# Kernel optimization log

Measured on AMD Instinct MI355X. Metric: run time of the kernel, lower is better.

Reference implementation:

```python
"""Hybrid diffusion / flow-matching backbone layer over latent tokens with a context prefix.

One trunk layer (DEPTH of them) with parallel head groups (Hymba-style):
  adaLN-modulated RMSNorm -> ONE combined input projection whose columns are split between
  (A) bidirectional multi-scale retention (RetNet, chunkwise-recurrent form) and
  (B) multi-head latent attention (DeepSeek-V3 MLA: low-rank q / kv, decoupled rotary key),
  head-group outputs concatenated -> ONE output projection -> gated residual;
  adaLN-modulated RMSNorm -> squared-ReLU MLP -> gated residual; final RMSNorm.
Context tokens share all layer weights, are modulated by c_ctx instead of c and read only
context; latent tokens read all context tokens and all latent tokens.

Inputs:  x (BATCH, SEQ, D_MODEL), c (BATCH, D_MODEL), ctx (BATCH, CTX_LEN, D_MODEL),
         c_ctx (D_MODEL,), per-layer weights stacked on a leading DEPTH axis.
Output:  latent stream (BATCH, SEQ, D_MODEL).
"""
import math
import jax, jax.numpy as jnp
from jax import lax
import numpy as np

D_MODEL = 1024
BATCH = 16
SEQ = 2048
DEPTH = 1

CTX_LEN = 256
GRID_W = 64
RET_HEADS = 4
RET_DK = 64
RET_DV = 128
RET_CHUNK = 128
MLA_HEADS = 4
MLA_NOPE = 128
MLA_ROPE = 64
MLA_V = 128
Q_LORA = 384
KV_LORA = 256
D_MIX = RET_HEADS * RET_DV + MLA_HEADS * MLA_V
D_FF = 4 * D_MODEL
ROPE_BASE = 10000.0
Q_BLOCK = 128
EPS = 1e-6
IN_SPLITS = (RET_HEADS * RET_DK, RET_HEADS * RET_DK, RET_HEADS * RET_DV, RET_HEADS * RET_DV,
             Q_LORA, KV_LORA, MLA_ROPE)
IN_COLS = sum(IN_SPLITS)
SPLIT_POINTS = tuple(int(v) for v in np.cumsum(IN_SPLITS)[:-1])


def rms_norm(x, g):
    x32 = x.astype(jnp.float32)
    y = x32 * lax.rsqrt(jnp.mean(x32 * x32, axis=-1, keepdims=True) + EPS)
    return (y * g.astype(jnp.float32)).astype(x.dtype)


def modulate(h, shift, scale):
    return h * (1 + scale) + shift


def axial_rope_tables(rows, dim):
    """2-D axial rotary tables: first dim/4 rotation pairs follow the row, next dim/4 the column."""
    row = jnp.repeat(jnp.arange(rows, dtype=jnp.float32), GRID_W)
    col = jnp.tile(jnp.arange(GRID_W, dtype=jnp.float32), rows)
    n_freq = dim // 4
    freq = ROPE_BASE ** (-jnp.arange(n_freq, dtype=jnp.float32) / n_freq)
    ang = jnp.concatenate([row[:, None] * freq, col[:, None] * freq], axis=-1)
    return jnp.cos(ang)[:, None, :], jnp.sin(ang)[:, None, :]


def apply_rope(x, cos, sin):
    half = x.shape[-1] // 2
    x1, x2 = x[..., :half], x[..., half:]
    return jnp.concatenate([x1 * cos - x2 * sin, x2 * cos + x1 * sin], axis=-1).astype(x.dtype)


def retention_chunked(q, k, v, log_gamma, s0):
    """Chunkwise-recurrent retention, one direction.
    S_t = gamma S_{t-1} + k_t^T v_t (starting from s0), o_t = q_t S_t.
    q, k: (B, L, H, dk); v: (B, L, H, dv); log_gamma: (H,); s0: (B, H, dk, dv)."""
    B, L, H, dk = q.shape
    dv = v.shape[-1]
    n = L // RET_CHUNK
    qc = q.reshape(B, n, RET_CHUNK, H, dk)
    kc = k.reshape(B, n, RET_CHUNK, H, dk)
    vc = v.reshape(B, n, RET_CHUNK, H, dv)
    pos = jnp.arange(RET_CHUNK, dtype=jnp.float32)
    diff = pos[:, None] - pos[None, :]
    dec = jnp.where(diff >= 0, jnp.exp(log_gamma[:, None, None] * jnp.maximum(diff, 0.0)), 0.0)
    scores = jnp.einsum('bnihd,bnjhd->bnhij', qc, kc) * dec
    o_intra = jnp.einsum('bnhij,bnjhe->bnihe', scores, vc)
    w_k = jnp.exp(log_gamma[:, None] * (RET_CHUNK - 1 - pos)[None, :])
    kv = jnp.einsum('bnjhd,hj,bnjhe->bnhde', kc, w_k, vc).astype(jnp.float32)
    chunk_decay = jnp.exp(log_gamma * RET_CHUNK)[:, None, None]

    def step(s, kv_n):
        return chunk_decay * s + kv_n, s

    _, s_prev = lax.scan(step, s0.astype(jnp.float32), jnp.moveaxis(kv, 1, 0))
    w_q = jnp.exp(log_gamma[:, None] * (pos + 1.0)[None, :])
    o_cross = jnp.einsum('bnihd,hi,nbhde->bnihe', qc, w_q, s_prev)
    return (o_intra + o_cross).reshape(B, L, H, dv)


def retention_final_state(k, v, log_gamma):
    """State after scanning a whole sequence from zero: sum_j gamma^(L-1-j) k_j^T v_j."""
    L = k.shape[1]
    w = jnp.exp(log_gamma[:, None] * (L - 1 - jnp.arange(L, dtype=jnp.float32))[None, :])
    return jnp.einsum('blhd,hl,blhe->bhde', k, w, v).astype(jnp.float32)


def retention_mix(q, k, v, gate, lg_f, lg_b, g_ret, s_f, s_b):
    """Bidirectional retention: forward scan + backward scan (own decays, own start states),
    summed, per-head GroupNorm, swish output gate. Returns (B, L, H*dv)."""
    B, L, H, dv = v.shape
    o_f = retention_chunked(q, k, v, lg_f, s_f)
    o_b = retention_chunked(q[:, ::-1], k[:, ::-1], v[:, ::-1], lg_b, s_b)[:, ::-1]
    o = (o_f + o_b).astype(jnp.float32)
    mu = jnp.mean(o, axis=-1, keepdims=True)
    var = jnp.mean(jnp.square(o - mu), axis=-1, keepdims=True)
    o = (o - mu) * lax.rsqrt(var + EPS) * g_ret.astype(jnp.float32).reshape(H, dv)
    return (o.reshape(B, L, H * dv) * jax.nn.silu(gate.astype(jnp.float32))).astype(gate.dtype)


def attend(q, k, v):
    s = jnp.einsum('bqhd,bkhd->bhqk', q, k).astype(jnp.float32) * (1.0 / math.sqrt(q.shape[-1]))
    p = jax.nn.softmax(s, axis=-1)
    return jnp.einsum('bhqk,bkhe->bqhe', p.astype(v.dtype), v)


def blocked_attention(q, k, v):
    """Dense bidirectional attention swept over 128-query blocks."""
    B, L, H, d = q.shape
    qb = q.reshape(B, L // Q_BLOCK, Q_BLOCK, H, d).swapaxes(0, 1)
    out = lax.map(lambda qi: attend(qi, k, v), qb)
    return out.swapaxes(0, 1).reshape(B, L, H, v.shape[-1])


def head_group_inputs(h, w_in, g_q, w_uq, g_kv, w_ukv):
    """Single combined input projection, then each head group's own transforms."""
    B, L, _ = h.shape
    r_q, r_k, r_v, r_g, c_q, c_kv, k_pe = jnp.split(h @ w_in, SPLIT_POINTS, axis=-1)
    r_q = r_q.reshape(B, L, RET_HEADS, RET_DK)
    r_k = r_k.reshape(B, L, RET_HEADS, RET_DK) * (RET_DK ** -0.5)
    r_v = r_v.reshape(B, L, RET_HEADS, RET_DV)
    q = (rms_norm(c_q, g_q) @ w_uq).reshape(B, L, MLA_HEADS, MLA_NOPE + MLA_ROPE)
    kv = (rms_norm(c_kv, g_kv) @ w_ukv).reshape(B, L, MLA_HEADS, MLA_NOPE + MLA_V)
    q_nope, q_pe = q[..., :MLA_NOPE], q[..., MLA_NOPE:]
    k_nope, m_v = kv[..., :MLA_NOPE], kv[..., MLA_NOPE:]
    k_pe = k_pe[:, :, None, :]
    return r_q, r_k, r_v, r_g, q_nope, q_pe, k_nope, k_pe, m_v


def mla_qk(q_nope, q_pe, k_nope, k_pe):
    q = jnp.concatenate([q_nope, q_pe], axis=-1)
    k = jnp.concatenate([k_nope, jnp.broadcast_to(k_pe, k_nope.shape[:-1] + (MLA_ROPE,))], axis=-1)
    return q, k


def sq_relu_mlp(h, w1, w2):
    return jnp.square(jax.nn.relu(h @ w1)) @ w2


def setup_inputs(seed: int = 0) -> dict:
    key = jax.random.key(seed)
    ks = jax.random.split(key, 24)
    f32 = jnp.float32

    def nrm(k, shape, scale):
        return jax.random.normal(k, shape, f32) * scale

    base_logit = jnp.log(2.0 ** (5.0 + jnp.arange(RET_HEADS, dtype=f32)) - 1.0)
    return {
        "x": nrm(ks[0], (BATCH, SEQ, D_MODEL), 1.0),
        "c": nrm(ks[1], (BATCH, D_MODEL), 1.0),
        "ctx": nrm(ks[2], (BATCH, CTX_LEN, D_MODEL), 1.0),
        "c_ctx": nrm(ks[3], (D_MODEL,), 1.0),
        "w_ada": nrm(ks[4], (DEPTH, D_MODEL, 6 * D_MODEL), 0.5 * D_MODEL ** -0.5),
        "b_ada": nrm(ks[5], (DEPTH, 6 * D_MODEL), 0.01),
        "g_attn": 1.0 + nrm(ks[6], (DEPTH, D_MODEL), 0.05),
        "g_ffn": 1.0 + nrm(ks[7], (DEPTH, D_MODEL), 0.05),
        "w_in": nrm(ks[8], (DEPTH, D_MODEL, IN_COLS), D_MODEL ** -0.5),
        "ret_decay_fwd": base_logit + nrm(ks[9], (DEPTH, RET_HEADS), 0.1),
        "ret_decay_bwd": base_logit + nrm(ks[10], (DEPTH, RET_HEADS), 0.1),
        "g_ret": 1.0 + nrm(ks[11], (DEPTH, RET_HEADS * RET_DV), 0.05),
        "g_q_lora": 1.0 + nrm(ks[12], (DEPTH, Q_LORA), 0.05),
        "w_uq": nrm(ks[13], (DEPTH, Q_LORA, MLA_HEADS * (MLA_NOPE + MLA_ROPE)), Q_LORA ** -0.5),
        "g_kv_lora": 1.0 + nrm(ks[14], (DEPTH, KV_LORA), 0.05),
        "w_ukv": nrm(ks[15], (DEPTH, KV_LORA, MLA_HEADS * (MLA_NOPE + MLA_V)), KV_LORA ** -0.5),
        "w_out": nrm(ks[16], (DEPTH, D_MIX, D_MODEL), D_MIX ** -0.5),
        "w_ff1": nrm(ks[17], (DEPTH, D_MODEL, D_FF), D_MODEL ** -0.5),
        "w_ff2": nrm(ks[18], (DEPTH, D_FF, D_MODEL), D_FF ** -0.5),
        "g_final": 1.0 + nrm(ks[19], (D_MODEL,), 0.05),
    }


def reference(x, c, ctx, c_ctx, w_ada, b_ada, g_attn, g_ffn, w_in, ret_decay_fwd, ret_decay_bwd,
              g_ret, g_q_lora, w_uq, g_kv_lora, w_ukv, w_out, w_ff1, w_ff2, g_final):
    B, L, _ = x.shape
    rows = L // GRID_W
    cos, sin = axial_rope_tables(rows, RET_DK)
    for l in range(DEPTH):
        mod = jax.nn.silu(c) @ w_ada[l] + b_ada[l]
        mod_c = jax.nn.silu(c_ctx) @ w_ada[l] + b_ada[l]
        sh_a, sc_a, gt_a, sh_f, sc_f, gt_f = [m[:, None, :] for m in jnp.split(mod, 6, axis=-1)]
        csh_a, csc_a, cgt_a, csh_f, csc_f, cgt_f = jnp.split(mod_c, 6, axis=-1)

        h = modulate(rms_norm(x, g_attn[l]), sh_a, sc_a)
        hc = modulate(rms_norm(ctx, g_attn[l]), csh_a, csc_a)
        rq, rk, rv, rg, qn, qp, kn, kp, mv = head_group_inputs(h, w_in[l], g_q_lora[l], w_uq[l],
                                                                g_kv_lora[l], w_ukv[l])
        rqc, rkc, rvc, rgc, qnc, qpc, knc, kpc, mvc = head_group_inputs(hc, w_in[l], g_q_lora[l], w_uq[l],
                                                                        g_kv_lora[l], w_ukv[l])
        rq, rk = apply_rope(rq, cos, sin), apply_rope(rk, cos, sin)
        qp, kp = apply_rope(qp, cos, sin), apply_rope(kp, cos, sin)

        lg_f = jax.nn.log_sigmoid(ret_decay_fwd[l].astype(jnp.float32))
        lg_b = jax.nn.log_sigmoid(ret_decay_bwd[l].astype(jnp.float32))
        s_f = retention_final_state(rkc, rvc, lg_f)
        s_b = retention_final_state(rkc[:, ::-1], rvc[:, ::-1], lg_b)
        y_ret = retention_mix(rq, rk, rv, rg, lg_f, lg_b, g_ret[l], s_f, s_b)

        q_m, k_m = mla_qk(qn, qp, kn, kp)
        q_mc, k_mc = mla_qk(qnc, qpc, knc, kpc)
        y_mla = blocked_attention(q_m, jnp.concatenate([k_mc, k_m], axis=1),
                                  jnp.concatenate([mvc, mv], axis=1)).reshape(B, L, MLA_HEADS * MLA_V)

        x_mid = x + gt_a * (jnp.concatenate([y_ret, y_mla], axis=-1) @ w_out[l])

        if l + 1 < DEPTH:
            zero_state = jnp.zeros((B, RET_HEADS, RET_DK, RET_DV), jnp.float32)
            y_ret_c = retention_mix(rqc, rkc, rvc, rgc, lg_f, lg_b, g_ret[l], zero_state, zero_state)
            y_mla_c = attend(q_mc, k_mc, mvc).reshape(B, CTX_LEN, MLA_HEADS * MLA_V)
            ctx = ctx + cgt_a * (jnp.concatenate([y_ret_c, y_mla_c], axis=-1) @ w_out[l])
            ctx = ctx + cgt_f * sq_relu_mlp(modulate(rms_norm(ctx, g_ffn[l]), csh_f, csc_f),
                                            w_ff1[l], w_ff2[l])

        x = x_mid + gt_f * sq_relu_mlp(modulate(rms_norm(x_mid, g_ffn[l]), sh_f, sc_f),
                                       w_ff1[l], w_ff2[l])
    return rms_norm(x, g_final)
```

## Files before the change

kernel.hip:

```cpp
#include <hip/hip_runtime.h>
#include <hip/hip_bf16.h>
#include <hip/hip_cooperative_groups.h>
#include <cstdio>
#include <cstdint>
namespace cg = cooperative_groups;

constexpr int DM = 1024, NB = 16, SEQ = 2048, CTXL = 256, TOK = SEQ + CTXL, MALL = NB * TOK, MLAT = NB * SEQ;
constexpr int NIN = 2240, NINP = 2304, DFF = 4096, QL = 384, KVL = 256, NQ = 768, NKV = 1024;
constexpr float EPS = 1e-6f;
constexpr int C_RQ = 0, C_RK = 256, C_RV = 512, C_RG = 1024, C_CQ = 1536, C_CKV = 1920, C_KPE = 2176;
constexpr size_t MiB = 1u << 20;
constexpr size_t WS_MOD = 0, WS_ROPE = MiB / 2, WS_WIN = 1 * MiB, WS_WUQ = 6 * MiB, WS_WUKV = 7 * MiB, WS_WOUT = 8 * MiB, WS_W1 = 10 * MiB, WS_W2 = 18 * MiB;
constexpr size_t WS_SSQ = 26 * MiB, WS_ST = 34 * MiB, WS_HN = 66 * MiB, WS_P = 138 * MiB, WS_Q = 300 * MiB, WS_KV = 354 * MiB, WS_CTL = 426 * MiB, CTL_BYTES = 16384, WS_END = 427 * MiB;
constexpr size_t WS_HID = WS_P;
static_assert(WS_P + (size_t)MALL * NINP * 2 <= WS_Q && WS_Q + (size_t)MALL * NQ * 2 <= WS_KV && WS_KV + (size_t)MALL * NKV * 2 <= WS_CTL && WS_HID + (size_t)MLAT * DFF * 2 <= WS_CTL, "ws map");
static_assert(WS_HN + (size_t)MALL * DM * 2 <= WS_P && WS_ST + (size_t)NB * 4 * 16 * 128 * 128 * 2 <= WS_HN && WS_SSQ + (size_t)MALL * 24 * 4 <= WS_ST, "ws map 2");
constexpr int LDS_BYTES = 147456;

#ifndef ATT_SDEPTH
#define ATT_SDEPTH 1
#endif
#ifndef ATT_NQREG
#define ATT_NQREG 12
#endif
namespace pg8 {
#define PG8_LAS __attribute__((address_space(3)))
typedef unsigned short bf16_t;
typedef short bf16x8 __attribute__((ext_vector_type(8)));
typedef float f32x4 __attribute__((ext_vector_type(4)));
typedef unsigned u32x4 __attribute__((ext_vector_type(4)));
constexpr int BM = 256, BK = 64, HALF = 128, HTB = HALF * BK * 2  , STAGE_BYTES = 8 * HTB, NXCD = 8, WGM = 8;

__host__ __device__ __forceinline__ int lds_byte(int r, int c) { const int st = (r >> 4) * 2 + (c >> 5), rr = r & 15, cc = c & 31, ob = rr * 64 + cc * 2; return st * 1024 + (ob ^ (((ob >> 9) & 1) << 5)); }
__host__ __device__ __forceinline__ void stage_rc(int b, int& R, int& C) { const int st = b / 1024, sb = b % 1024, swz = sb ^ (((sb >> 9) & 1) << 5); R = (st >> 1) * 16 + swz / 64; C = (st & 1) * 32 + (swz % 64) / 2; }
__host__ __device__ __forceinline__ int perm32(int rho) { const int n = rho >> 4, i = rho & 15; return 8 * (i >> 2) + 4 * n + (i & 3); }

struct Unit { int pm, pn; };
struct Gemm { const bf16_t* A; const bf16_t* Bt; int M, N, K, lda; };

struct StaticOrder {
    int nM, nN, nwg, G, c;
    __host__ __device__ void init(int M, int N, int G_, int c_) { nM = M / BM; nN = N / BM; nwg = nM * nN; G = G_; c = c_; }
    __host__ __device__ bool next(int i, Unit& u) const {
        const long L = (long)i * G + c; if (L >= nwg) return false;
        int wgid = (int)L; { const int q = nwg / NXCD, r = nwg % NXCD, xcd = wgid % NXCD, off = wgid / NXCD; wgid = (xcd < r ? xcd * (q + 1) : r * (q + 1) + (xcd - r) * q) + off; }
        const int nig = WGM * nN, gid = wgid / nig, fm = gid * WGM, gsz = (nM - fm) < WGM ? (nM - fm) : WGM;
        u.pm = fm + ((wgid % nig) % gsz); u.pn = (wgid % nig) / gsz; return true;
    }
    __device__ __forceinline__ void a_ready(const Unit&) const {}
    __device__ __forceinline__ void done(const Unit&) const {}
};

__device__ __forceinline__ unsigned cvt_pk_bf16(float lo, float hi) { unsigned r; asm volatile("v_cvt_pk_bf16_f32 %0, %1, %2" : "=v"(r) : "v"(lo), "v"(hi)); return r; }
typedef float f32x2 __attribute__((ext_vector_type(2)));
__device__ __forceinline__ void store8(bf16_t* p, const f32x4 v0, const f32x4 v1) {
    u32x4 w; w.x = cvt_pk_bf16(v0[0], v0[1]); w.y = cvt_pk_bf16(v0[2], v0[3]); w.z = cvt_pk_bf16(v1[0], v1[1]); w.w = cvt_pk_bf16(v1[2], v1[3]); *(u32x4*)p = w;
}
__device__ __forceinline__ void rope8(f32x4& v0, f32x4& v1, const float* cs) {
    const f32x4 a = *(const f32x4*)cs, b = *(const f32x4*)(cs + 4); f32x4 o0, o1;
    o0[0] = v0[0] * a[0] - v0[1] * a[1]; o0[1] = v0[1] * a[0] + v0[0] * a[1]; o0[2] = v0[2] * a[2] - v0[3] * a[3]; o0[3] = v0[3] * a[2] + v0[2] * a[3];
    o1[0] = v1[0] * b[0] - v1[1] * b[1]; o1[1] = v1[1] * b[0] + v1[0] * b[1]; o1[2] = v1[2] * b[2] - v1[3] * b[3]; o1[3] = v1[3] * b[2] + v1[2] * b[3];
    v0 = o0; v1 = o1;
}
__device__ __forceinline__ float dot4(const f32x4 a) { return (a[0] * a[0] + a[1] * a[1]) + (a[2] * a[2] + a[3] * a[3]); }
struct EpiInProj {
    static constexpr bool PERM = true, AFTER_DRAIN = false;
    bf16_t* P; float* ssq; const float* rope;
    __device__ __forceinline__ void operator()(const f32x4 (&acc)[2][2][4][2], const Unit& u, int wr, int wc, int fr, int fq) const {
        const int pmw = u.pm % 9; const bool latent = pmw != 0;
        const int trow0 = (pmw - 1) * 256 + wr * 64 + fr, row0 = u.pm * BM + wr * 64 + fr;
#pragma unroll
        for (int bj = 0; bj < 2; ++bj) {
            const int seg = u.pn * 2 + bj, col0 = u.pn * BM + bj * HALF + wc * 32 + 8 * fq;
            int kind;
            if (seg < 2) kind = 1; else if (seg < 4) kind = 2; else if (seg < 12) kind = 0; else if (seg < 17) kind = 3; else kind = (wc < 2) ? 1 : 4;
            if (kind != 4) {
                const float sc = (kind == 2) ? 0.125f : 1.f; const bool dorope = latent && (kind == 1 || kind == 2);
                const int i0 = (col0 & 63) >> 1, slot = (u.pn - 6) * 8 + bj * 4 + wc;
#pragma unroll
                for (int ai = 0; ai < 2; ++ai)
#pragma unroll
                    for (int m = 0; m < 4; ++m) {
                        f32x4 v0 = acc[ai][bj][m][0] * sc, v1 = acc[ai][bj][m][1] * sc; const int roff = ai * HALF + m * 16;
                        if (dorope) rope8(v0, v1, rope + ((size_t)(trow0 + roff) * 32 + i0) * 2);
                        if (kind == 3) { float s = dot4(v0) + dot4(v1); s += __shfl_xor(s, 16); s += __shfl_xor(s, 32); if (fq == 0) ssq[(size_t)(row0 + roff) * 24 + slot] = s; }
                        store8(P + (size_t)(row0 + roff) * NINP + col0, v0, v1);
                    }
            }
        }
    }
};
struct EpiUpQ {
    static constexpr bool PERM = true, AFTER_DRAIN = false;
    bf16_t* Q;
    __device__ __forceinline__ void operator()(const f32x4 (&acc)[2][2][4][2], const Unit& u, int wr, int wc, int fr, int fq) const {
        const int row0 = u.pm * BM + wr * 64 + fr;
#pragma unroll
        for (int bj = 0; bj < 2; ++bj) {
            const int col0 = u.pn * BM + bj * HALF + wc * 32 + 8 * fq;
#pragma unroll
            for (int ai = 0; ai < 2; ++ai)
#pragma unroll
                for (int m = 0; m < 4; ++m) store8(Q + (size_t)(row0 + ai * HALF + m * 16) * NQ + col0, acc[ai][bj][m][0], acc[ai][bj][m][1]);
        }
    }
};
struct EpiUpKV {
    static constexpr bool PERM = true, AFTER_DRAIN = false;
    bf16_t* KV; const float* ssq;
    __device__ __forceinline__ void operator()(const f32x4 (&acc)[2][2][4][2], const Unit& u, int wr, int wc, int fr, int fq) const {
        const int row0 = u.pm * BM + wr * 64 + fr;
#pragma unroll
        for (int ai = 0; ai < 2; ++ai)
#pragma unroll
            for (int m = 0; m < 4; ++m) { const int roff = ai * HALF + m * 16;
                const float* s = ssq + (size_t)(row0 + roff) * 24 + 12; const f32x4 a = *(const f32x4*)s, b = *(const f32x4*)(s + 4);
                const float t = ((a[0] + a[1]) + (a[2] + a[3])) + ((b[0] + b[1]) + (b[2] + b[3])); const float rs = rsqrtf(t * (1.f / KVL) + EPS);
#pragma unroll
                for (int bj = 0; bj < 2; ++bj) { const int col0 = u.pn * BM + bj * HALF + wc * 32 + 8 * fq;
                    store8(KV + (size_t)(row0 + roff) * NKV + col0, acc[ai][bj][m][0] * rs, acc[ai][bj][m][1] * rs); }
                asm volatile("" ::: "memory"); }
    }
};
struct EpiGateRes {
    static constexpr bool PERM = true, AFTER_DRAIN = false;
    const float* base; float* out; const float* gate;
    __device__ __forceinline__ void operator()(const f32x4 (&acc)[2][2][4][2], const Unit& u, int wr, int wc, int fr, int fq) const {
        const int row0 = u.pm * BM + wr * 64 + fr, b = u.pm >> 3;
#pragma unroll
        for (int bj = 0; bj < 2; ++bj) {
            const int col0 = u.pn * BM + bj * HALF + wc * 32 + 8 * fq;
            const f32x4 g0 = *(const f32x4*)(gate + (size_t)b * 6144 + col0), g1 = *(const f32x4*)(gate + (size_t)b * 6144 + col0 + 4);
#pragma unroll
            for (int ai = 0; ai < 2; ++ai)
#pragma unroll
                for (int m = 0; m < 4; ++m) { const size_t off = (size_t)(row0 + ai * HALF + m * 16) * DM + col0;
                    const f32x4 x0 = *(const f32x4*)(base + off), x1 = *(const f32x4*)(base + off + 4);
                    *(f32x4*)(out + off) = x0 + g0 * acc[ai][bj][m][0]; *(f32x4*)(out + off + 4) = x1 + g1 * acc[ai][bj][m][1]; }
        }
    }
};
struct EpiRelu2 {
    static constexpr bool PERM = true, AFTER_DRAIN = false;
    bf16_t* H;
    __device__ __forceinline__ void operator()(const f32x4 (&acc)[2][2][4][2], const Unit& u, int wr, int wc, int fr, int fq) const {
        const int row0 = u.pm * BM + wr * 64 + fr;
#pragma unroll
        for (int bj = 0; bj < 2; ++bj) {
            const int col0 = u.pn * BM + bj * HALF + wc * 32 + 8 * fq;
#pragma unroll
            for (int ai = 0; ai < 2; ++ai)
#pragma unroll
                for (int m = 0; m < 4; ++m) { f32x4 v0 = acc[ai][bj][m][0], v1 = acc[ai][bj][m][1];
#pragma unroll
                    for (int e = 0; e < 4; ++e) { const float a = fmaxf(v0[e], 0.f), c = fmaxf(v1[e], 0.f); v0[e] = a * a; v1[e] = c * c; }
                    store8(H + (size_t)(row0 + ai * HALF + m * 16) * DFF + col0, v0, v1); }
        }
    }
};
template <class Epi, class Sched, bool ALIGN_EPI = false, bool SP2 = false>
__device__ __forceinline__ void gemm_phase(PG8_LAS unsigned char* lds, const Gemm g, const Sched& S, const Epi& E) {
    int tid_ = threadIdx.x; asm volatile("" : "+v"(tid_));
    const int tid = tid_, wid = __builtin_amdgcn_readfirstlane(tid >> 6), lane = tid & 63, wr = wid >> 2, wc = wid & 3, fr = lane & 15, fq = lane >> 4;
    const int K = g.K, nt = K / BK;
    unsigned voffA[2], voffB[2];
#pragma unroll
    for (int i = 0; i < 2; ++i) { int R, C; stage_rc(tid * 16 + i * 8192, R, C); const int Rb = Epi::PERM ? ((R & ~31) + perm32(R & 31)) : R;
        voffA[i] = (unsigned)(R * g.lda + C) * 2u; voffB[i] = (unsigned)(Rb * K + C) * 2u; }
    const size_t kstep = (size_t)(BK * 2);
    const size_t hstepA = (size_t)HALF * g.lda * 2, hstepB = (size_t)HALF * K * 2;
    const size_t tstepA = 2 * hstepA, tstepB = 2 * hstepB;
    const unsigned ldsw = (unsigned)wid * 1024u;
    const int aoff = lds_byte(wr * 64 + fr, fq * 8), boff = lds_byte(wc * 32 + fr, fq * 8);
#define PG8_SA(b, h) (((b) * 2 + (h)) * HTB)
#define PG8_SB(b, h) ((4 + (b) * 2 + (h)) * HTB)
#define PG8_STAGE(bufoff, gbase, voff) do { _Pragma("unroll") for (int _i = 0; _i < 2; ++_i) \
        __builtin_amdgcn_global_load_lds((const unsigned*)((const char*)(gbase) + (voff)[_i]), (PG8_LAS unsigned*)(lds + (bufoff) + ldsw + _i * 8192), 16, 0, 0); } while (0)
#define PG8_LDA(dst, b, h) do { _Pragma("unroll") for (int m = 0; m < 4; ++m) _Pragma("unroll") for (int k = 0; k < 2; ++k) dst[m][k] = *(const PG8_LAS bf16x8*)(lds + PG8_SA(b, h) + aoff + m * 2048 + k * 1024); } while (0)
#define PG8_LDB(dst, b, h) do { _Pragma("unroll") for (int n = 0; n < 2; ++n) _Pragma("unroll") for (int k = 0; k < 2; ++k) dst[n][k] = *(const PG8_LAS bf16x8*)(lds + PG8_SB(b, h) + boff + n * 2048 + k * 1024); } while (0)
#define PG8_MMA(ai, bj, At, Bt) do { __builtin_amdgcn_s_setprio(1); _Pragma("unroll") for (int m = 0; m < 4; ++m) _Pragma("unroll") for (int n = 0; n < 2; ++n) _Pragma("unroll") for (int k = 0; k < 2; ++k) \
        acc[ai][bj][m][n] = __builtin_amdgcn_mfma_f32_16x16x32_bf16(Bt[n][k], At[m][k], acc[ai][bj][m][n], 0, 0, 0); __builtin_amdgcn_s_setprio(0); } while (0)
#define PG8_WAIT_V(n) asm volatile("s_waitcnt vmcnt(" #n ")" ::: "memory")
#define PG8_WAIT_L(n) asm volatile("s_waitcnt lgkmcnt(" #n ")" ::: "memory")
#define PG8_BAR __builtin_amdgcn_s_barrier()
#define PG8_SCHED __builtin_amdgcn_sched_barrier(0)
    Unit cur, nxt; int ui = 0;
    if (!S.next(0, cur)) return;
    f32x4 acc[2][2][4][2];
#pragma unroll
    for (int a = 0; a < 2; ++a)
#pragma unroll
        for (int b = 0; b < 2; ++b)
#pragma unroll
            for (int m = 0; m < 4; ++m)
#pragma unroll
                for (int n = 0; n < 2; ++n) acc[a][b][m][n] = (f32x4){0.f, 0.f, 0.f, 0.f};
    bf16x8 At[4][2], B0[2][2], B1[2][2];
    const char* cA = (const char*)g.A + (size_t)cur.pm * tstepA; const char* cB = (const char*)g.Bt + (size_t)cur.pn * tstepB;
    S.a_ready(cur);
    if constexpr (SP2) {
        PG8_STAGE(PG8_SB(0, 0), cB, voffB); PG8_STAGE(PG8_SB(0, 1), cB + hstepB, voffB); PG8_STAGE(PG8_SA(0, 0), cA, voffA); PG8_STAGE(PG8_SA(0, 1), cA + hstepA, voffA);
        if (wr == 1) PG8_BAR;
        PG8_WAIT_V(2); PG8_BAR;
        PG8_STAGE(PG8_SB(1, 0), cB + kstep, voffB); PG8_STAGE(PG8_SA(1, 0), cA + kstep, voffA); PG8_STAGE(PG8_SB(1, 1), cB + hstepB + kstep, voffB);
        PG8_WAIT_V(6); PG8_BAR;
    } else {
        PG8_STAGE(PG8_SB(0, 0), cB, voffB); PG8_STAGE(PG8_SA(0, 0), cA, voffA); PG8_STAGE(PG8_SB(0, 1), cB + hstepB, voffB); PG8_STAGE(PG8_SA(0, 1), cA + hstepA, voffA);
        if (wr == 1) PG8_BAR;
        PG8_WAIT_V(4); PG8_BAR;
        PG8_STAGE(PG8_SB(1, 0), cB + kstep, voffB); PG8_STAGE(PG8_SA(1, 0), cA + kstep, voffA); PG8_STAGE(PG8_SB(1, 1), cB + hstepB + kstep, voffB);
        PG8_WAIT_V(6); PG8_BAR;
    }
    for (;;) {
        const bool has_next = S.next(ui + 1, nxt);
        const char* nA = has_next ? (const char*)g.A + (size_t)nxt.pm * tstepA : cA; const char* nB = has_next ? (const char*)g.Bt + (size_t)nxt.pn * tstepB : cB;
#pragma nounroll
        for (int t = 0; t < nt; t += 2) {
            const bool last = (t == nt - 2);
            const char* a1 = cA + (size_t)(t + 1) * kstep;
            const char* a2 = last ? nA : cA + (size_t)(t + 2) * kstep; const char* b2 = last ? nB : cB + (size_t)(t + 2) * kstep;
            const char* a3 = a2 + kstep; const char* b3 = b2 + kstep;
            if (last && has_next) S.a_ready(nxt);
            if constexpr (SP2) {
            PG8_LDB(B0, 0, 0); PG8_LDB(B1, 0, 1); PG8_SCHED; PG8_LDA(At, 0, 0); PG8_STAGE(PG8_SA(1, 1), a1 + hstepA, voffA);
            PG8_WAIT_V(8); PG8_WAIT_L(0); PG8_BAR; PG8_MMA(0, 0, At, B0); PG8_MMA(0, 1, At, B1); PG8_BAR; PG8_SCHED;
            PG8_LDA(At, 0, 1); PG8_STAGE(PG8_SB(0, 0), b2, voffB); PG8_STAGE(PG8_SB(0, 1), b2 + hstepB, voffB); PG8_STAGE(PG8_SA(0, 0), a2, voffA);
            PG8_WAIT_V(8); PG8_WAIT_L(0); PG8_BAR; PG8_MMA(1, 0, At, B0); PG8_MMA(1, 1, At, B1); PG8_BAR; PG8_SCHED;
            PG8_LDB(B0, 1, 0); PG8_LDB(B1, 1, 1); PG8_SCHED; PG8_LDA(At, 1, 0); PG8_STAGE(PG8_SA(0, 1), a2 + hstepA, voffA);
            PG8_WAIT_V(8); PG8_WAIT_L(0); PG8_BAR; PG8_MMA(0, 0, At, B0); PG8_MMA(0, 1, At, B1); PG8_BAR; PG8_SCHED;
            PG8_LDA(At, 1, 1); PG8_STAGE(PG8_SB(1, 0), b3, voffB); PG8_STAGE(PG8_SB(1, 1), b3 + hstepB, voffB); PG8_STAGE(PG8_SA(1, 0), a3, voffA);
            PG8_WAIT_V(8); PG8_WAIT_L(0); PG8_BAR; PG8_MMA(1, 0, At, B0); PG8_MMA(1, 1, At, B1); PG8_BAR; PG8_SCHED;
            } else {
            PG8_LDB(B0, 0, 0); PG8_SCHED; PG8_LDA(At, 0, 0); PG8_STAGE(PG8_SA(1, 1), a1 + hstepA, voffA);
            PG8_WAIT_L(8); PG8_BAR; PG8_WAIT_L(0); PG8_MMA(0, 0, At, B0); PG8_BAR; PG8_SCHED;
            PG8_LDB(B1, 0, 1); PG8_STAGE(PG8_SB(0, 0), b2, voffB);
            PG8_BAR; PG8_WAIT_L(0); PG8_MMA(0, 1, At, B1); PG8_BAR;
            PG8_LDA(At, 0, 1); PG8_STAGE(PG8_SA(0, 0), a2, voffA);
            PG8_BAR; PG8_WAIT_L(0); PG8_MMA(1, 0, At, B0); PG8_BAR; PG8_SCHED;
            PG8_STAGE(PG8_SB(0, 1), b2 + hstepB, voffB);
            PG8_WAIT_V(6); PG8_BAR; PG8_MMA(1, 1, At, B1); PG8_BAR;
            PG8_LDB(B0, 1, 0); PG8_SCHED; PG8_LDA(At, 1, 0); PG8_STAGE(PG8_SA(0, 1), a2 + hstepA, voffA);
            PG8_WAIT_L(8); PG8_BAR; PG8_WAIT_L(0); PG8_MMA(0, 0, At, B0); PG8_BAR; PG8_SCHED;
            PG8_LDB(B1, 1, 1); PG8_STAGE(PG8_SB(1, 0), b3, voffB);
            PG8_BAR; PG8_WAIT_L(0); PG8_MMA(0, 1, At, B1); PG8_BAR;
            PG8_LDA(At, 1, 1); PG8_STAGE(PG8_SA(1, 0), a3, voffA);
            PG8_BAR; PG8_WAIT_L(0); PG8_MMA(1, 0, At, B0); PG8_BAR; PG8_SCHED;
            PG8_STAGE(PG8_SB(1, 1), b3 + hstepB, voffB);
            PG8_WAIT_V(6); PG8_BAR; PG8_MMA(1, 1, At, B1); PG8_BAR;
            }
        }
        if constexpr (ALIGN_EPI) { if (wr == 0) PG8_BAR; }
        if constexpr (!Epi::AFTER_DRAIN) { E(acc, cur, wr, wc, fr, fq); S.done(cur); }
        if (!has_next) break;
#pragma unroll
        for (int a = 0; a < 2; ++a)
#pragma unroll
            for (int b = 0; b < 2; ++b)
#pragma unroll
                for (int m = 0; m < 4; ++m)
#pragma unroll
                    for (int n = 0; n < 2; ++n) acc[a][b][m][n] = (f32x4){0.f, 0.f, 0.f, 0.f};
        cur = nxt; cA = nA; cB = nB; ++ui;
        if constexpr (ALIGN_EPI) { if (wr == 1) PG8_BAR; }
    }
    PG8_WAIT_V(0);
    if constexpr (!ALIGN_EPI) { if (wr == 0) PG8_BAR; }
    PG8_BAR;
    if constexpr (Epi::AFTER_DRAIN) { E.fused(acc, cur, wr, wc, fr, fq, lds, wid, lane); S.done(cur); }
#undef PG8_SA
#undef PG8_SB
#undef PG8_STAGE
#undef PG8_LDA
#undef PG8_LDB
#undef PG8_MMA
#undef PG8_WAIT_V
#undef PG8_WAIT_L
#undef PG8_BAR
#undef PG8_SCHED
}
}
namespace att {
using bf16 = __hip_bfloat16;
using bf16x8 = __attribute__((ext_vector_type(8))) short;
using s16x4  = __attribute__((ext_vector_type(4))) short;
using f32x16 = __attribute__((ext_vector_type(16))) float;
using u32x4  = __attribute__((ext_vector_type(4))) unsigned;
using f32x4  = __attribute__((ext_vector_type(4))) float;
constexpr int NW = 8, QBLK = 32, KVBLK = 64;
constexpr float SCALE = 0.07216878364870323f;
constexpr float THR = 8.f;
constexpr int SDEPTH = ATT_SDEPTH;
constexpr int SHM_V = 16384, SHM_K = 24576;
constexpr int LDQ = NQ, LDK = NKV, LDP = NINP, LDO = DM;
constexpr int SHM_ATTN = 2 * SHM_V + 2 * SHM_K + NW * 64 * 4;
#define KSWZ(row, colB) ((row) * 384 + ((colB) ^ (((row) & 7) << 4)))
#define SBAR() __builtin_amdgcn_sched_barrier(0)
__device__ __forceinline__ int crow(int r, int hi) { return (r & 3) + 8 * (r >> 2) + 4 * hi; }
__device__ __forceinline__ unsigned cvtpk(float lo, float hi) { unsigned r; asm volatile("v_cvt_pk_bf16_f32 %0, %1, %2" : "=v"(r) : "v"(lo), "v"(hi)); return r; }
__device__ __forceinline__ float bf2f(short s) { return __uint_as_float(((unsigned)(unsigned short)s) << 16); }
__device__ __forceinline__ bf16x8 ld8(const bf16* p) { return *reinterpret_cast<const bf16x8*>(p); }
__device__ __forceinline__ bf16x8 scale8(bf16x8 v, float s) {
  u32x4 w = {cvtpk(bf2f(v[0]) * s, bf2f(v[1]) * s), cvtpk(bf2f(v[2]) * s, bf2f(v[3]) * s), cvtpk(bf2f(v[4]) * s, bf2f(v[5]) * s), cvtpk(bf2f(v[6]) * s, bf2f(v[7]) * s)};
  return *reinterpret_cast<bf16x8*>(&w);
}

__device__ __forceinline__ void partialSM(f32x16& p0, f32x16& p1, float& m_reg, float& mn, float& alpha) {
  constexpr float C = SCALE * 1.4426950408889634f;
  float pmax = p0[0]; for (int r = 1; r < 16; ++r) pmax = fmaxf(pmax, p0[r]); for (int r = 0; r < 16; ++r) pmax = fmaxf(pmax, p1[r]);
  { auto rr = __builtin_amdgcn_permlane32_swap(__float_as_uint(pmax), __float_as_uint(pmax), false, false);
    pmax = fmaxf(__uint_as_float(rr[0]), __uint_as_float(rr[1])); }
  if (__builtin_expect(__all(pmax - m_reg <= THR / SCALE), 1)) { mn = m_reg; alpha = 1.f; }
  else { mn = fmaxf(m_reg, pmax); alpha = __builtin_amdgcn_exp2f((m_reg - mn) * C); m_reg = mn; }
  float mnC = -mn * C;
  for (int r = 0; r < 16; ++r) p0[r] = fmaf(p0[r], C, mnC); for (int r = 0; r < 16; ++r) p1[r] = fmaf(p1[r], C, mnC);
  for (int r = 0; r < 16; ++r) p0[r] = __builtin_amdgcn_exp2f(p0[r]);
}
#define PK4(P, BASE, OUT) do { unsigned a0 = cvtpk(P[BASE + 0], P[BASE + 1]), a1 = cvtpk(P[BASE + 2], P[BASE + 3]);   \
    unsigned b0 = cvtpk(P[BASE + 4], P[BASE + 5]), b1 = cvtpk(P[BASE + 6], P[BASE + 7]);                              \
    auto r0 = __builtin_amdgcn_permlane32_swap(a0, b0, false, false); auto r1 = __builtin_amdgcn_permlane32_swap(a1, b1, false, false); \
    u32x4 w = {r0[0], r1[0], r0[1], r1[1]}; OUT = *reinterpret_cast<bf16x8*>(&w); } while (0)
__device__ __forceinline__ void finishSM(f32x16& p0, f32x16& p1, float alpha, float& l_reg, bf16x8& pa0, bf16x8& pa1, bf16x8& pa2, bf16x8& pa3) {
  for (int r = 0; r < 16; ++r) p1[r] = __builtin_amdgcn_exp2f(p1[r]);
  float ps = 0; for (int r = 0; r < 16; ++r) ps += p0[r]; for (int r = 0; r < 16; ++r) ps += p1[r];
  { auto rr = __builtin_amdgcn_permlane32_swap(__float_as_uint(ps), __float_as_uint(ps), false, false);
    ps = __uint_as_float(rr[0]) + __uint_as_float(rr[1]); }
  l_reg = l_reg * alpha + ps;
  PK4(p0, 0, pa0); PK4(p0, 8, pa1); PK4(p1, 0, pa2); PK4(p1, 8, pa3);
}
__device__ __forceinline__ void qkt(f32x16& p0, f32x16& p1, const bf16* Ks, const bf16x8* qr, int r32, int hi) {
  p0 = f32x16{}; p1 = f32x16{};
#pragma unroll
  for (int d0 = 0; d0 < 12; ++d0) { int cb = (d0 * 16 + hi * 8) * 2;
    bf16x8 b0 = *reinterpret_cast<const bf16x8*>((const char*)Ks + KSWZ(r32, cb));
    bf16x8 b1 = *reinterpret_cast<const bf16x8*>((const char*)Ks + KSWZ(32 + r32, cb));
    p0 = __builtin_amdgcn_mfma_f32_32x32x16_bf16(b0, qr[d0], p0, 0, 0, 0);
    p1 = __builtin_amdgcn_mfma_f32_32x32x16_bf16(b1, qr[d0], p1, 0, 0, 0); }
}
__device__ __forceinline__ int v_st(int k, int c) { const int kk = (k & ~0xC) | ((k & 4) << 1) | ((k & 8) >> 1); return ((kk >> 3) * 4 + (c >> 5)) * 512 + ((kk & 7) * 32 + (c & 31)) * 2; }
__device__ __forceinline__ int v_rd_base(int lane) { return ((lane & 3) << 3) | (((lane >> 2) & 3) << 6) | (((lane >> 4) & 1) << 5) | (((lane >> 5) & 1) << 8); }
constexpr int v_rd_off(int d0, int ks, int half) { return d0 * 512 + ks * 4096 + half * 2048; }
template <int OFF> __device__ __forceinline__ s16x4 tr_read(int vb) {
  s16x4 r; asm volatile("ds_read_b64_tr_b16 %0, %1 offset:%2" : "=&v"(r) : "v"(vb), "i"(OFF) : "memory"); return r;
}
#define PKF(L, H) (bf16x8){L[0], L[1], L[2], L[3], H[0], H[1], H[2], H[3]}
template <int D0> __device__ __forceinline__ void pv_one(f32x16& od, int vb, bf16x8 pa0, bf16x8 pa1, bf16x8 pa2, bf16x8 pa3) {
  const s16x4 l0 = tr_read<v_rd_off(D0, 0, 0)>(vb), h0 = tr_read<v_rd_off(D0, 0, 1)>(vb), l1 = tr_read<v_rd_off(D0, 1, 0)>(vb), h1 = tr_read<v_rd_off(D0, 1, 1)>(vb);
  const s16x4 l2 = tr_read<v_rd_off(D0, 2, 0)>(vb), h2 = tr_read<v_rd_off(D0, 2, 1)>(vb), l3 = tr_read<v_rd_off(D0, 3, 0)>(vb), h3 = tr_read<v_rd_off(D0, 3, 1)>(vb);
  asm volatile("s_waitcnt lgkmcnt(0)" ::: "memory"); SBAR();
  od = __builtin_amdgcn_mfma_f32_32x32x16_bf16(pa0, PKF(l0, h0), od, 0, 0, 0);
  od = __builtin_amdgcn_mfma_f32_32x32x16_bf16(pa1, PKF(l1, h1), od, 0, 0, 0);
  od = __builtin_amdgcn_mfma_f32_32x32x16_bf16(pa2, PKF(l2, h2), od, 0, 0, 0);
  od = __builtin_amdgcn_mfma_f32_32x32x16_bf16(pa3, PKF(l3, h3), od, 0, 0, 0);
}
__device__ __forceinline__ void pv_d0(f32x16* o, int vb, bf16x8 pa0, bf16x8 pa1, bf16x8 pa2, bf16x8 pa3) {
  pv_one<0>(o[0], vb, pa0, pa1, pa2, pa3); pv_one<1>(o[1], vb, pa0, pa1, pa2, pa3); pv_one<2>(o[2], vb, pa0, pa1, pa2, pa3); pv_one<3>(o[3], vb, pa0, pa1, pa2, pa3);
}
__device__ __forceinline__ void attn_body(const bf16* __restrict__ Qb, const bf16* __restrict__ Kh, const bf16* __restrict__ Vh, const bf16* __restrict__ Pe,
                                          bf16* __restrict__ Ob, const float* __restrict__ ropeq, const float* __restrict__ ssqq, int seq, char* lds) {
  int tid_ = threadIdx.x; asm volatile("" : "+v"(tid_));
  const int tid = tid_, wid = tid >> 6, lane = tid & 63, r32 = lane & 31, hi = lane >> 5;
  bf16* V_lds = (bf16*)lds; bf16* K_lds = (bf16*)(lds + 2 * SHM_V);
  float* ws = (float*)(lds + 2 * SHM_V + 2 * SHM_K) + wid * 64; float* li_l = ws; float* al_l = ws + 32;
  float m_reg = -1e30f, l_reg = 0; f32x16 o[4] = {}; bf16x8 qr[12];
  const bf16* Qw = Qb + (long)(wid * QBLK + r32) * LDQ + hi * 8;
  float qrs; { const float* s = ssqq + (long)(wid * QBLK + r32) * 24; const f32x4 a = *(const f32x4*)s, b = *(const f32x4*)(s + 4), c = *(const f32x4*)(s + 8);
    qrs = rsqrtf((((a[0] + a[1]) + (a[2] + a[3])) + ((b[0] + b[1]) + (b[2] + b[3])) + ((c[0] + c[1]) + (c[2] + c[3]))) * (1.f / QL) + EPS); }
#pragma unroll
  for (int d0 = 0; d0 < 8; ++d0) qr[d0] = scale8(ld8(Qw + d0 * 16), qrs);
  { const float* rp = ropeq + ((long)(wid * QBLK + r32) * 32 + hi * 4) * 2;
#pragma unroll
    for (int d0 = 0; d0 < 4; ++d0) { const bf16x8 raw = ld8(Qw + (8 + d0) * 16); const f32x4 ca = *(const f32x4*)(rp + d0 * 16), cb_ = *(const f32x4*)(rp + d0 * 16 + 4);
      const float x0 = bf2f(raw[0]) * qrs, x1 = bf2f(raw[1]) * qrs, x2 = bf2f(raw[2]) * qrs, x3 = bf2f(raw[3]) * qrs, x4 = bf2f(raw[4]) * qrs, x5 = bf2f(raw[5]) * qrs, x6 = bf2f(raw[6]) * qrs, x7 = bf2f(raw[7]) * qrs;
      u32x4 w = {cvtpk(x0 * ca[0] - x1 * ca[1], x1 * ca[0] + x0 * ca[1]), cvtpk(x2 * ca[2] - x3 * ca[3], x3 * ca[2] + x2 * ca[3]),
                 cvtpk(x4 * cb_[0] - x5 * cb_[1], x5 * cb_[0] + x4 * cb_[1]), cvtpk(x6 * cb_[2] - x7 * cb_[3], x7 * cb_[2] + x6 * cb_[3])};
      qr[8 + d0] = *reinterpret_cast<bf16x8*>(&w); } }
  const int sr = tid >> 4, sc = (tid & 15) * 8, vst0 = v_st(sr, sc), vst1 = v_st(32 + sr, sc);
  const int pr = tid >> 3, pc = (tid & 7) * 8;
  const int vb0 = (int)(uintptr_t)V_lds + v_rd_base(lane);
  bf16x8 vs0, vs1, ks0, ks1, kp;
#define SLOAD(k0) do { vs0 = ld8(&Vh[(long)((k0) + sr) * LDK + sc]); vs1 = ld8(&Vh[(long)((k0) + 32 + sr) * LDK + sc]); \
    ks0 = ld8(&Kh[(long)((k0) + sr) * LDK + sc]); ks1 = ld8(&Kh[(long)((k0) + 32 + sr) * LDK + sc]); kp = ld8(&Pe[(long)((k0) + pr) * LDP + pc]); } while (0)
#define SWRITE(b) do { *(bf16x8*)((char*)V_lds + (b) * SHM_V + vst0) = vs0; *(bf16x8*)((char*)V_lds + (b) * SHM_V + vst1) = vs1; const int kc = sc * 2; \
    *(bf16x8*)((char*)K_lds + (b) * SHM_K + KSWZ(sr, kc)) = ks0; *(bf16x8*)((char*)K_lds + (b) * SHM_K + KSWZ(32 + sr, kc)) = ks1;                  \
    *(bf16x8*)((char*)K_lds + (b) * SHM_K + KSWZ(pr, 256 + pc * 2)) = kp; } while (0)
#define RESC(a) do { if (__any((a) < 1.f)) { if (hi == 0) al_l[r32] = (a); asm volatile("s_waitcnt lgkmcnt(0)" ::: "memory"); \
    for (int d = 0; d < 4; ++d) for (int r = 0; r < 16; ++r) o[d][r] *= al_l[crow(r, hi)]; } } while (0)
  const int NT = seq / KVBLK;
  SLOAD(0); asm volatile("s_waitcnt vmcnt(0)" ::: "memory"); SWRITE(0); SLOAD(KVBLK); __syncthreads();
  for (int j = 0; j < NT; ++j) {
    const int bs = j & 1;
    f32x16 p0, p1; float mn, al; bf16x8 pa0, pa1, pa2, pa3;
    qkt(p0, p1, (const bf16*)((const char*)K_lds + bs * SHM_K), qr, r32, hi);
    partialSM(p0, p1, m_reg, mn, al);
    RESC(al);
    finishSM(p0, p1, al, l_reg, pa0, pa1, pa2, pa3); SBAR();
    pv_d0(o, vb0 + bs * SHM_V, pa0, pa1, pa2, pa3);
    if (j + 1 < NT) { SWRITE(bs ^ 1); if (j + 2 < NT) SLOAD((j + 2) * KVBLK); }
    __syncthreads();
  }
  if (hi == 0) li_l[r32] = l_reg; asm volatile("s_waitcnt lgkmcnt(0)" ::: "memory");
  float rli[16];
#pragma unroll
  for (int r = 0; r < 16; ++r) rli[r] = __builtin_amdgcn_rcpf(li_l[crow(r, hi)]);
  bf16* Ow = Ob + (long)(wid * QBLK) * LDO;
#pragma unroll
  for (int r = 0; r < 16; ++r) { int orow = crow(r, hi);
    for (int d0 = 0; d0 < 4; ++d0) Ow[(long)orow * LDO + d0 * 32 + r32] = __float2bfloat16(o[d0][r] * rli[r]); }
#undef SLOAD
#undef SWRITE
#undef RESC
}

__device__ __forceinline__ void ret_states(int item, const bf16* __restrict__ P, bf16* __restrict__ St, const float* dec_f, const float* dec_b, char* lds) {
  int tid_ = threadIdx.x; asm volatile("" : "+v"(tid_));
  const int tid = tid_, wid = tid >> 6, lane = tid & 63, r32 = lane & 31, hi = lane >> 5;
  const int b = item >> 3, h = (item >> 1) & 3, dir = item & 1;
  const float dl = (dir ? dec_b : dec_f)[h];
  const float l2 = -log1pf(expf(-dl)) * 1.4426950408889634f;
  const float decay128 = exp2f(l2 * 128.f);
  char* Kimg = lds; char* Vimg = lds + 32768;
  const int db = wid & 1, vbk = wid >> 1;
  f32x16 acc = {};
  bf16x8 kreg[2], vreg[4]; int koff[2], voff[4]; float kw[2];
#pragma unroll
  for (int q = 0; q < 2; ++q) { const int c = tid + 512 * q, row = c >> 3, col = (c & 7) * 8; koff[q] = (row >> 6) * 16384 + v_st(row & 63, col); kw[q] = exp2f(l2 * (float)(dir ? row : 127 - row)); }
#pragma unroll
  for (int q = 0; q < 4; ++q) { const int c = tid + 512 * q, row = c >> 4, col = (c & 15) * 8; voff[q] = (row >> 6) * 16384 + v_st(row & 63, col); }
  const int ka = (int)(uintptr_t)Kimg + v_rd_base(lane) + db * 512, va = (int)(uintptr_t)Vimg + v_rd_base(lane) + vbk * 512;
#define R1_ROWBASE(s) (b * TOK + (dir == 0 ? ((s) < 2 ? (s) * 128 : 256 + ((s) - 2) * 128) : ((s) < 2 ? (1 - (s)) * 128 : 256 + (17 - (s)) * 128)))
#define R1_LOAD(s) do { const long rb = R1_ROWBASE(s); \
    _Pragma("unroll") for (int q = 0; q < 2; ++q) { const int c = tid + 512 * q; kreg[q] = ld8(P + (rb + (c >> 3)) * LDP + C_RK + h * 64 + (c & 7) * 8); } \
    _Pragma("unroll") for (int q = 0; q < 4; ++q) { const int c = tid + 512 * q; vreg[q] = ld8(P + (rb + (c >> 4)) * LDP + C_RV + h * 128 + (c & 15) * 8); } } while (0)
#define R1_STORE(n) do { bf16* dst = St + ((long)((b * 4 + h) * 16 + (n)) * 128 + dir * 64 + db * 32) * 128 + vbk * 32 + r32; \
    _Pragma("unroll") for (int r = 0; r < 16; ++r) dst[crow(r, hi) * 128] = __float2bfloat16(acc[r]); } while (0)
  R1_LOAD(0);
  for (int s = 0; s < 17; ++s) {
#pragma unroll
    for (int q = 0; q < 2; ++q) *(bf16x8*)(Kimg + koff[q]) = scale8(kreg[q], kw[q]);
#pragma unroll
    for (int q = 0; q < 4; ++q) *(bf16x8*)(Vimg + voff[q]) = vreg[q];
    __syncthreads();
    if (s + 1 < 17) R1_LOAD(s + 1);
    if (s >= 2) { const int n = dir == 0 ? s - 2 : 17 - s; R1_STORE(n); }
#pragma unroll
    for (int r = 0; r < 16; ++r) acc[r] *= decay128;
#define R1_STEP(KT, KS) do { const s16x4 al = tr_read<(KT) * 16384 + v_rd_off(0, KS, 0)>(ka), ah = tr_read<(KT) * 16384 + v_rd_off(0, KS, 1)>(ka); \
      const s16x4 bl = tr_read<(KT) * 16384 + v_rd_off(0, KS, 0)>(va), bh = tr_read<(KT) * 16384 + v_rd_off(0, KS, 1)>(va); \
      asm volatile("s_waitcnt lgkmcnt(0)" ::: "memory"); SBAR(); \
      acc = __builtin_amdgcn_mfma_f32_32x32x16_bf16(PKF(al, ah), PKF(bl, bh), acc, 0, 0, 0); } while (0)
    R1_STEP(0, 0); R1_STEP(0, 1); R1_STEP(0, 2); R1_STEP(0, 3); R1_STEP(1, 0); R1_STEP(1, 1); R1_STEP(1, 2); R1_STEP(1, 3);
    __syncthreads();
  }
  { const int n = dir == 0 ? 15 : 0; R1_STORE(n); }
#undef R1_STEP
#undef R1_LOAD
#undef R1_STORE
#undef R1_ROWBASE
}
template <int DV2> __device__ __forceinline__ void pv_two(f32x16* o, int vb, bf16x8 pa0, bf16x8 pa1, bf16x8 pa2, bf16x8 pa3) {
  pv_one<0>(o[0], vb, pa0, pa1, pa2, pa3); pv_one<1>(o[1], vb, pa0, pa1, pa2, pa3);
}
__device__ __forceinline__ void ret_chunk(int b, int h, int n, const bf16* __restrict__ P, const bf16* __restrict__ St, const float* __restrict__ g_ret,
                                          float l2f, float l2b, bf16* __restrict__ Y, char* lds) {
  int tid_ = threadIdx.x; asm volatile("" : "+v"(tid_));
  const int tid = tid_, wid = tid >> 6, lane = tid & 63, r32 = lane & 31, hi = lane >> 5, wq = wid & 3, dvh = wid >> 2;
  char* Kt = lds; char* Vimg = lds + 16384; char* Simg = lds + 49152; float* Ot = (float*)lds;
  const long rowbase = (long)b * TOK + 256 + n * 128;
  bf16x8 qr[4];
  { const bf16* qp = P + (rowbase + 32 * wq + r32) * LDP + C_RQ + h * 64 + hi * 8;
#pragma unroll
    for (int d0 = 0; d0 < 4; ++d0) qr[d0] = ld8(qp + d0 * 16); }
#define KS128(row, colB) ((row) * 128 + ((colB) ^ (((row) & 7) << 4)))
  { bf16x8 kreg[2], vreg[4], sreg[4];
#pragma unroll
    for (int q = 0; q < 2; ++q) { const int c = tid + 512 * q; kreg[q] = ld8(P + (rowbase + (c >> 3)) * LDP + C_RK + h * 64 + (c & 7) * 8); }
#pragma unroll
    for (int q = 0; q < 4; ++q) { const int c = tid + 512 * q; vreg[q] = ld8(P + (rowbase + (c >> 4)) * LDP + C_RV + h * 128 + (c & 15) * 8);
      sreg[q] = ld8(St + ((long)((b * 4 + h) * 16 + n) * 128 + (c >> 4)) * 128 + (c & 15) * 8); }
#pragma unroll
    for (int q = 0; q < 2; ++q) { const int c = tid + 512 * q, row = c >> 3, col = (c & 7) * 8; *(bf16x8*)(Kt + KS128(row, col * 2)) = kreg[q]; }
#pragma unroll
    for (int q = 0; q < 4; ++q) { const int c = tid + 512 * q, row = c >> 4, col = (c & 15) * 8, off = (row >> 6) * 16384 + v_st(row & 63, col);
      *(bf16x8*)(Vimg + off) = vreg[q]; *(bf16x8*)(Simg + off) = sreg[q]; } }
  __syncthreads();
  f32x16 o[2] = {};
  const int i = 32 * wq + r32;
  const int vb = (int)(uintptr_t)Vimg + v_rd_base(lane) + dvh * 1024, sb = (int)(uintptr_t)Simg + v_rd_base(lane) + dvh * 1024;
#pragma nounroll
  for (int kt = 0; kt < 2; ++kt) {
    f32x16 p0 = {}, p1 = {};
#pragma unroll
    for (int d0 = 0; d0 < 4; ++d0) { const int cb = (d0 * 16 + hi * 8) * 2;
      const bf16x8 b0 = *reinterpret_cast<const bf16x8*>(Kt + KS128(64 * kt + r32, cb)), b1 = *reinterpret_cast<const bf16x8*>(Kt + KS128(64 * kt + 32 + r32, cb));
      p0 = __builtin_amdgcn_mfma_f32_32x32x16_bf16(b0, qr[d0], p0, 0, 0, 0); p1 = __builtin_amdgcn_mfma_f32_32x32x16_bf16(b1, qr[d0], p1, 0, 0, 0); }
#pragma unroll
    for (int r = 0; r < 16; ++r) { const int d0_ = i - (64 * kt + crow(r, hi)), d1_ = d0_ - 32;
      const float a0 = d0_ > 0 ? l2f * (float)d0_ : l2b * (float)(-d0_), a1 = d1_ > 0 ? l2f * (float)d1_ : l2b * (float)(-d1_);
      const float m0 = __builtin_amdgcn_exp2f(a0) * (d0_ == 0 ? 2.f : 1.f), m1 = __builtin_amdgcn_exp2f(a1) * (d1_ == 0 ? 2.f : 1.f);
      p0[r] *= m0; p1[r] *= m1; }
    bf16x8 pa0, pa1, pa2, pa3; PK4(p0, 0, pa0); PK4(p0, 8, pa1); PK4(p1, 0, pa2); PK4(p1, 8, pa3);
    pv_two<0>(o, vb + kt * 16384, pa0, pa1, pa2, pa3);
  }
  { const float sf = __builtin_amdgcn_exp2f(l2f * (float)(i + 1)), sbw = __builtin_amdgcn_exp2f(l2b * (float)(128 - i));
    pv_two<0>(o, sb, scale8(qr[0], sf), scale8(qr[1], sf), scale8(qr[2], sf), scale8(qr[3], sf));
    pv_two<0>(o, sb + 16384, scale8(qr[0], sbw), scale8(qr[1], sbw), scale8(qr[2], sbw), scale8(qr[3], sbw)); }
  __syncthreads();
#pragma unroll
  for (int d = 0; d < 2; ++d)
#pragma unroll
    for (int r = 0; r < 16; ++r) Ot[(32 * wq + crow(r, hi)) * 132 + 64 * dvh + 32 * d + r32] = o[d][r];
  __syncthreads();
  { const int row = tid >> 2, qd = tid & 3; const float* op = Ot + row * 132 + qd * 32;
    f32x4 v[8]; float s = 0.f;
#pragma unroll
    for (int j = 0; j < 8; ++j) { v[j] = *(const f32x4*)(op + 4 * j); s += (v[j][0] + v[j][1]) + (v[j][2] + v[j][3]); }
    s += __shfl_xor(s, 1); s += __shfl_xor(s, 2); const float mu = s * (1.f / 128.f); float q2 = 0.f;
#pragma unroll
    for (int j = 0; j < 8; ++j) { v[j] = v[j] - mu; q2 += (v[j][0] * v[j][0] + v[j][1] * v[j][1]) + (v[j][2] * v[j][2] + v[j][3] * v[j][3]); }
    q2 += __shfl_xor(q2, 1); q2 += __shfl_xor(q2, 2); const float rstd = rsqrtf(q2 * (1.f / 128.f) + EPS);
    const bf16* gp = P + (rowbase + row) * LDP + C_RG + h * 128 + qd * 32; const float* grp = g_ret + h * 128 + qd * 32;
    bf16* yp = Y + ((long)b * SEQ + n * 128 + row) * DM + h * 128 + qd * 32;
#pragma unroll
    for (int j = 0; j < 4; ++j) { const bf16x8 g8 = ld8(gp + 8 * j); const f32x4 ga = *(const f32x4*)(grp + 8 * j), gb = *(const f32x4*)(grp + 8 * j + 4); float y[8];
#pragma unroll
      for (int e = 0; e < 8; ++e) { const float gt = bf2f(g8[e]), sg = gt / (1.f + __expf(-gt)); const float ov = e < 4 ? v[2 * j][e] * ga[e] : v[2 * j + 1][e - 4] * gb[e - 4]; y[e] = ov * rstd * sg; }
      u32x4 w = {cvtpk(y[0], y[1]), cvtpk(y[2], y[3]), cvtpk(y[4], y[5]), cvtpk(y[6], y[7])}; *(u32x4*)(yp + 8 * j) = w; } }
  __syncthreads();
#undef KS128
}
#undef KSWZ
#undef SBAR
#undef PK4
#undef PKF
}
#define LAS __attribute__((address_space(3)))
typedef unsigned short bf16r;
typedef unsigned v4u __attribute__((ext_vector_type(4)));
typedef float f32x4 __attribute__((ext_vector_type(4)));
__device__ __forceinline__ unsigned f2bf(float f) { unsigned u = __builtin_bit_cast(unsigned, f); return (u + 0x7fffu + ((u >> 16) & 1u)) >> 16; }
__device__ __forceinline__ unsigned pk2(float lo, float hi) { return f2bf(lo) | (f2bf(hi) << 16); }
__device__ __forceinline__ float wave_sum(float v) {
#pragma unroll
    for (int o = 1; o < 64; o <<= 1) v += __shfl_xor(v, o);
    return v;
}
__device__ __forceinline__ int ileave64(int n) { const int d = n & 63; return (n & ~63) + (d < 32 ? 2 * d : 2 * (d - 32) + 1); }
template <int MAP> __device__ __forceinline__ int colmap(int n) {
    if (MAP == 1) return (n < 512 || n >= C_KPE) ? ileave64(n) : n;
    if (MAP == 2) { const int w = n % 192; return w >= 128 ? (n - w) + 128 + ileave64(w - 128) : n; }
    return n;
}
template <int MAP> __device__ __forceinline__ void transpose_item(const float* __restrict__ W, int K, int N, bf16r* __restrict__ WT, const float* __restrict__ kscale, float* scr, int item, int lane) {
    const int nblk = N / 32, kb = item / nblk, nb = item % nblk, k0 = 64 * kb, n0 = 32 * nb;
#pragma unroll 8
    for (int i = 0; i < 32; ++i) { const int kk = 2 * i + (lane >> 5); float v = W[(size_t)(k0 + kk) * N + n0 + (lane & 31)]; if (kscale) v *= kscale[k0 + kk]; scr[kk * 33 + (lane & 31)] = v; }
    asm volatile("s_waitcnt lgkmcnt(0)" ::: "memory");
    const int c = lane & 7;
#pragma unroll
    for (int j = 0; j < 4; ++j) { const int n = (lane >> 3) + 8 * j; const float* s = scr + (8 * c) * 33 + n;
        v4u o; o.x = pk2(s[0 * 33], s[1 * 33]); o.y = pk2(s[2 * 33], s[3 * 33]); o.z = pk2(s[4 * 33], s[5 * 33]); o.w = pk2(s[6 * 33], s[7 * 33]);
        *(v4u*)(WT + (size_t)colmap<MAP>(n0 + n) * K + k0 + 8 * c) = o; }
    asm volatile("s_waitcnt lgkmcnt(0)" ::: "memory");
}
__device__ __forceinline__ void norm_mod_row(const float* __restrict__ xrow, const float* __restrict__ g, const float* __restrict__ sh, const float* __restrict__ sc, bf16r* __restrict__ orow, int lane) {
    const f32x4* xr = (const f32x4*)xrow + lane; f32x4 v[4]; float s = 0.f;
#pragma unroll
    for (int j = 0; j < 4; ++j) { v[j] = xr[64 * j]; s += (v[j][0] * v[j][0] + v[j][1] * v[j][1]) + (v[j][2] * v[j][2] + v[j][3] * v[j][3]); }
    const float rstd = rsqrtf(wave_sum(s) * (1.f / DM) + EPS);
    unsigned long long* o8 = (unsigned long long*)orow + lane;
#pragma unroll
    for (int j = 0; j < 4; ++j) { const f32x4 gg = ((const f32x4*)g)[lane + 64 * j], hh = ((const f32x4*)sh)[lane + 64 * j], cc = ((const f32x4*)sc)[lane + 64 * j];
        const f32x4 y = (v[j] * rstd * gg) * (cc + 1.f) + hh;
        o8[64 * j] = (unsigned long long)pk2(y[0], y[1]) | ((unsigned long long)pk2(y[2], y[3]) << 32); }
}

#define RLX_AGENT __ATOMIC_RELAXED, __HIP_MEMORY_SCOPE_AGENT
#define XB_TMO      128
#define XB_XCNT(j)  (256  + 64 * (j))
#define XB_XSUB(j)  (1280 + 64 * (j))
#define XB_XGEN(j)  (2304 + 64 * (j))
#define XB_TOP      3328
#define XB_TOPGEN   3392
#define XCD_BAR_WORDS 3456
#define XB_SPIN_CAP (1u << 18)

__device__ __forceinline__ unsigned xb_ld(unsigned* p)              { return __hip_atomic_load(p, __ATOMIC_RELAXED, __HIP_MEMORY_SCOPE_AGENT); }
__device__ __forceinline__ unsigned xb_add(unsigned* p, unsigned v) { return __hip_atomic_fetch_add(p, v, __ATOMIC_RELAXED, __HIP_MEMORY_SCOPE_AGENT); }
__device__ __forceinline__ unsigned xb_xcc_id() { return (unsigned)__builtin_amdgcn_s_getreg((3 << 11) | 20) & 0xFu; }
#define XB_SPIN(cond, bar) do { unsigned _sp = 0; while (cond) { __builtin_amdgcn_s_sleep(1); \
    if ((++_sp & 255u) == 0u) { if (xb_ld(&(bar)[XB_TMO])) break; if (_sp > XB_SPIN_CAP) { atomicAdd(&(bar)[XB_TMO], 1u); break; } } } } while (0)

struct XcdBarrier {
    unsigned* bar; unsigned x;
    volatile LAS unsigned* st;
};

__device__ __forceinline__ XcdBarrier xcd_barrier_post(unsigned* bar, volatile LAS unsigned* st) {
    XcdBarrier b; b.bar = bar; b.x = xb_xcc_id(); b.st = st;
    if (threadIdx.x == 0) (void)xb_add(&bar[XB_XCNT(b.x)], 1u);
    return b;
}
__device__ __forceinline__ void xcd_barrier_complete(unsigned* bar, unsigned x, unsigned& nloc, unsigned& nx) {
    const unsigned G = gridDim.x * gridDim.y * gridDim.z;
    unsigned sum, cnt, mine, sp = 0u;
    for (;;) {
        sum = 0u; cnt = 0u; mine = 0u;
#pragma unroll
        for (unsigned j = 0; j < 16; ++j) { const unsigned c = xb_ld(&bar[XB_XCNT(j)]); sum += c; cnt += (c > 0u) ? 1u : 0u; mine = (j == x) ? c : mine; }
        if (sum == G) break;
        __builtin_amdgcn_s_sleep(1);
        if ((++sp & 255u) == 0u) { if (xb_ld(&bar[XB_TMO])) break; if (sp > XB_SPIN_CAP) { atomicAdd(&bar[XB_TMO], 1u); break; } }
    }
    nloc = mine > 0u ? mine : 1u; nx = cnt > 0u ? cnt : 1u;
}

__device__ __forceinline__ void xcd_barrier(const XcdBarrier& b) {
    asm volatile("s_waitcnt vmcnt(0)" ::: "memory");
    __syncthreads();
    if (threadIdx.x == 0) {
        unsigned* bar = b.bar;
        __builtin_amdgcn_s_waitcnt(0);
        unsigned nloc = b.st[0], nx = b.st[1];
        if (nloc == 0u) { xcd_barrier_complete(bar, b.x, nloc, nx); b.st[0] = nloc; b.st[1] = nx; }
        const unsigned old = xb_add(&bar[XB_XSUB(b.x)], 1u);
        const unsigned gen = old / nloc;
        if (old + 1u == (gen + 1u) * nloc) {
            __builtin_amdgcn_fence(__ATOMIC_RELEASE, "agent");
            asm volatile("s_waitcnt vmcnt(0)" ::: "memory");
            const unsigned og = xb_add(&bar[XB_TOP], 1u);
            const unsigned tg = og / nx;
            if (og + 1u == (tg + 1u) * nx) xb_add(&bar[XB_TOPGEN], 1u);
            else XB_SPIN(xb_ld(&bar[XB_TOPGEN]) == tg, bar);
            __builtin_amdgcn_fence(__ATOMIC_ACQUIRE, "agent");
            xb_add(&bar[XB_XGEN(b.x)], 1u);
            asm volatile("s_waitcnt vmcnt(0)" ::: "memory");
        } else {
            XB_SPIN(xb_ld(&bar[XB_XGEN(b.x)]) == gen, bar);
            __builtin_amdgcn_fence(__ATOMIC_ACQUIRE, "agent");
            asm volatile("s_waitcnt vmcnt(0)" ::: "memory");
        }
    }
    __syncthreads();
}

#define LAUNDER_V(x) asm volatile("" : "+v"(x))
#define LAUNDER_S(x) asm volatile("" : "+s"(x))
#ifdef PROBE_SYNC2
#define GSYNC() do { xcd_barrier(xbar); xcd_barrier(xbar); } while (0)
#else
#define GSYNC() xcd_barrier(xbar)
#endif
#ifndef PROBE_ATT_REP
#define PROBE_ATT_REP 1
#endif
#ifndef PROBE_RET_REP
#define PROBE_RET_REP 1
#endif
struct Args { const float* in[20]; float* out; unsigned char* ws; };
__global__ void __launch_bounds__(512, 2) fwd_megakernel(Args a) {
    extern __shared__ __attribute__((aligned(16))) unsigned char lds[];
    cg::grid_group grid = cg::this_grid();
    const int tid = threadIdx.x, lane = tid & 63, wave = __builtin_amdgcn_readfirstlane(tid >> 6), G = gridDim.x, bx = blockIdx.x;
    const int gw = bx * 8 + wave, NGW = G * 8;
    unsigned char* ws = a.ws;
    const float *x = a.in[0], *cvec = a.in[1], *ctx = a.in[2], *c_ctx = a.in[3], *w_ada = a.in[4], *b_ada = a.in[5], *g_attn = a.in[6], *g_ffn = a.in[7], *w_in = a.in[8],
                *dec_f = a.in[9], *dec_b = a.in[10], *g_ret = a.in[11], *g_q = a.in[12], *w_uq = a.in[13], *g_kv = a.in[14], *w_ukv = a.in[15], *w_out = a.in[16], *w_ff1 = a.in[17], *w_ff2 = a.in[18], *g_final = a.in[19];
    float* mod = (float*)(ws + WS_MOD); float* rope = (float*)(ws + WS_ROPE); float* ssq = (float*)(ws + WS_SSQ);
    bf16r *WinT = (bf16r*)(ws + WS_WIN), *WuqT = (bf16r*)(ws + WS_WUQ), *WukvT = (bf16r*)(ws + WS_WUKV), *WoutT = (bf16r*)(ws + WS_WOUT), *W1T = (bf16r*)(ws + WS_W1), *W2T = (bf16r*)(ws + WS_W2);
    bf16r *HN = (bf16r*)(ws + WS_HN), *P = (bf16r*)(ws + WS_P), *Q = (bf16r*)(ws + WS_Q), *KV = (bf16r*)(ws + WS_KV), *ST = (bf16r*)(ws + WS_ST), *HID = (bf16r*)(ws + WS_HID);
    bf16r *Y = HN, *H2 = HN;
    PG8_LAS unsigned char* ldsl = (PG8_LAS unsigned char*)lds;
    volatile LAS unsigned* xst = (volatile LAS unsigned*)((LAS unsigned char*)lds + LDS_BYTES - 64);
    if (tid < 16) xst[tid] = 0u;
    __syncthreads();
    const XcdBarrier xbar = xcd_barrier_post((unsigned*)(ws + WS_CTL), xst);

#if !defined(NO_P0)
    if (bx < 96) {
        int tid = threadIdx.x, lane = tid & 63; LAUNDER_V(tid); LAUNDER_V(lane);
        float* sl = (float*)lds; float* red = (float*)(lds + 17 * 1024 * 4);
        for (int idx = tid; idx < 17 * 1024; idx += 512) { const int r = idx >> 10, k = idx & 1023; const float cv = r < 16 ? cvec[r * 1024 + k] : c_ctx[k]; sl[idx] = cv / (1.f + __expf(-cv)); }
        __syncthreads();
        const int n0 = bx * 64; float acc[17];
#pragma unroll
        for (int r = 0; r < 17; ++r) acc[r] = 0.f;
        for (int kk = 0; kk < 128; kk += 4) { const int k = wave * 128 + kk; const float* wp = w_ada + (size_t)k * 6144 + n0 + lane;
            const float w0 = wp[0], w1 = wp[6144], w2 = wp[2 * 6144], w3 = wp[3 * 6144];
#pragma unroll
            for (int r = 0; r < 17; ++r) { const f32x4 sv = *(const f32x4*)(sl + r * 1024 + k); acc[r] += (sv[0] * w0 + sv[1] * w1) + (sv[2] * w2 + sv[3] * w3); } }
#pragma unroll
        for (int r = 0; r < 17; ++r) red[(wave * 17 + r) * 64 + lane] = acc[r];
        __syncthreads();
        for (int idx = tid; idx < 17 * 64; idx += 512) { const int r = idx >> 6, l = idx & 63; float s = b_ada[n0 + l];
#pragma unroll
            for (int w = 0; w < 8; ++w) s += red[(w * 17 + r) * 64 + l];
            mod[r * 6144 + n0 + l] = s; }
        __syncthreads();
    }
    {
        int tid = threadIdx.x, lane = tid & 63; LAUNDER_V(tid); LAUNDER_V(lane);
        float* scr = (float*)(lds + wave * 16384);
        constexpr int I_IN = (DM / 64) * (NIN / 32), I_UQ = (QL / 64) * (NQ / 32), I_UKV = (KVL / 64) * (NKV / 32), I_OUT = (DM / 64) * (DM / 32), I_1 = (DM / 64) * (DFF / 32), I_2 = (DFF / 64) * (DM / 32);
        constexpr int NITEMS = I_IN + I_UQ + I_UKV + I_OUT + I_1 + I_2;
        for (int it = gw; it < NITEMS; it += NGW) {
            int r = it;
            if (r < I_IN) { transpose_item<1>(w_in, DM, NIN, WinT, nullptr, scr, r, lane); continue; } r -= I_IN;
            if (r < I_UQ) { transpose_item<2>(w_uq, QL, NQ, WuqT, g_q, scr, r, lane); continue; } r -= I_UQ;
            if (r < I_UKV) { transpose_item<0>(w_ukv, KVL, NKV, WukvT, g_kv, scr, r, lane); continue; } r -= I_UKV;
            if (r < I_OUT) { transpose_item<0>(w_out, DM, DM, WoutT, nullptr, scr, r, lane); continue; } r -= I_OUT;
            if (r < I_1) { transpose_item<0>(w_ff1, DM, DFF, W1T, nullptr, scr, r, lane); continue; } r -= I_1;
            transpose_item<0>(w_ff2, DFF, DM, W2T, nullptr, scr, r, lane);
        }
        for (int i = bx * 512 + tid; i < 64 * DM / 8; i += G * 512) ((v4u*)(WinT + (size_t)NIN * DM))[i] = (v4u){0u, 0u, 0u, 0u};
        for (int i = bx * 512 + tid; i < SEQ * 32; i += G * 512) { const int t = i >> 5, j = i & 31; const float pos = (float)(j < 16 ? (t >> 6) : (t & 63));
            const float freq = powf(10000.f, -(float)(j & 15) / 16.f); const float ang = pos * freq; rope[2 * i] = cosf(ang); rope[2 * i + 1] = sinf(ang); }
    }
#endif
    grid.sync();
    { int gw1 = gw, ln = lane; LAUNDER_S(gw1); LAUNDER_V(ln);
    for (int row = gw1; row < MALL; row += NGW) { const int b = row / TOK, j = row % TOK;
        const float* src = j < CTXL ? ctx + ((size_t)b * CTXL + j) * DM : x + ((size_t)b * SEQ + (j - CTXL)) * DM; const float* md = mod + (size_t)(j < CTXL ? 16 : b) * 6144;
        norm_mod_row(src, g_attn, md, md + 1024, HN + (size_t)row * DM, ln); } }
    GSYNC();
#if !defined(NO_GEMM)
    { pg8::Gemm g{HN, WinT, MALL, NINP, DM, DM}; pg8::StaticOrder S; S.init(MALL, NINP, G, bx);
      pg8::EpiInProj E{P, ssq, rope};
      pg8::gemm_phase<pg8::EpiInProj, pg8::StaticOrder, true, true>(ldsl, g, S, E); }
#endif
    GSYNC();
#if !defined(NO_R1)
    for (int rep = 0; rep < PROBE_RET_REP; ++rep)
    if (bx < 128) att::ret_states(bx, (const att::bf16*)P, (att::bf16*)ST, dec_f, dec_b, (char*)lds);
#endif
#if !defined(NO_GUQ)
    { pg8::Gemm g{P + C_CQ, WuqT, MALL, NQ, QL, NINP}; pg8::StaticOrder S; S.init(MALL, NQ, G, bx);
      pg8::EpiUpQ E{Q};
      pg8::gemm_phase<pg8::EpiUpQ, pg8::StaticOrder, true, true>(ldsl, g, S, E); }
#endif
#if !defined(NO_GUKV)
    { pg8::Gemm g{P + C_CKV, WukvT, MALL, NKV, KVL, NINP}; pg8::StaticOrder S; S.init(MALL, NKV, G, bx);
      pg8::EpiUpKV E{KV, ssq};
      pg8::gemm_phase<pg8::EpiUpKV, pg8::StaticOrder, true, true>(ldsl, g, S, E); }
#endif
    GSYNC();
#if !defined(NO_ATT)
    for (int rep = 0; rep < PROBE_ATT_REP; ++rep)
    for (int u = bx; u < 512; u += G) { const int xcd = u & 7, idx = u >> 3, bh = xcd * 8 + (idx >> 3), qb = idx & 7, b = bh >> 2, h = bh & 3;
        const size_t krow = (size_t)b * TOK;
        att::attn_body((const att::bf16*)Q + (krow + CTXL + qb * 256) * NQ + h * 192, (const att::bf16*)KV + krow * NKV + h * 256, (const att::bf16*)KV + krow * NKV + h * 256 + 128,
                       (const att::bf16*)P + krow * NINP + C_KPE, (att::bf16*)Y + ((size_t)b * SEQ + qb * 256) * DM + 512 + h * 128, rope + (size_t)qb * 256 * 64, ssq + (krow + CTXL + qb * 256) * 24, TOK, (char*)lds); }
#endif
#if !defined(NO_R2)
    for (int rep = 0; rep < PROBE_RET_REP; ++rep)
    for (int u = bx; u < 1024; u += G) { const int xcd = u & 7, idx = u >> 3, bh = xcd * 8 + (idx >> 4), n = idx & 15, b = bh >> 2, h = bh & 3;
        const float l2f = -log1pf(expf(-dec_f[h])) * 1.4426950408889634f, l2b = -log1pf(expf(-dec_b[h])) * 1.4426950408889634f;
        att::ret_chunk(b, h, n, (const att::bf16*)P, (const att::bf16*)ST, g_ret, l2f, l2b, (att::bf16*)Y, (char*)lds); }
#endif
    GSYNC();
#if !defined(NO_GOUT)
    { pg8::Gemm g{Y, WoutT, MLAT, DM, DM, DM}; pg8::StaticOrder S; S.init(MLAT, DM, G, bx);
      pg8::EpiGateRes E{x, a.out, mod + 2048};
      pg8::gemm_phase<pg8::EpiGateRes, pg8::StaticOrder, true, true>(ldsl, g, S, E); }
#endif
    GSYNC();
    { int gw1 = gw, ln = lane; LAUNDER_S(gw1); LAUNDER_V(ln);
    for (int row = gw1; row < MLAT; row += NGW) { const float* md = mod + (size_t)(row / SEQ) * 6144;
        norm_mod_row(a.out + (size_t)row * DM, g_ffn, md + 3072, md + 4096, H2 + (size_t)row * DM, ln); } }
    GSYNC();
#if !defined(NO_GFF1)
    { pg8::Gemm g{H2, W1T, MLAT, DFF, DM, DM}; pg8::StaticOrder S; S.init(MLAT, DFF, G, bx);
      pg8::EpiRelu2 E{HID};
      pg8::gemm_phase<pg8::EpiRelu2, pg8::StaticOrder, true, true>(ldsl, g, S, E); }
#endif
    GSYNC();
#if !defined(NO_GFF2)
    { pg8::Gemm g{HID, W2T, MLAT, DM, DFF, DFF}; pg8::StaticOrder S; S.init(MLAT, DM, G, bx);
      pg8::EpiGateRes E{a.out, a.out, mod + 5120};
      pg8::gemm_phase<pg8::EpiGateRes, pg8::StaticOrder, true, true>(ldsl, g, S, E); }
#endif
    GSYNC();
    { int gw1 = gw, ln = lane; LAUNDER_S(gw1); LAUNDER_V(ln);
    for (int row = gw1; row < MLAT; row += NGW) { f32x4* xr = (f32x4*)(a.out + (size_t)row * DM) + ln; f32x4 v[4]; float s = 0.f;
#pragma unroll
        for (int j = 0; j < 4; ++j) { v[j] = xr[64 * j]; s += (v[j][0] * v[j][0] + v[j][1] * v[j][1]) + (v[j][2] * v[j][2] + v[j][3] * v[j][3]); }
        const float rstd = rsqrtf(wave_sum(s) * (1.f / DM) + EPS);
#pragma unroll
        for (int j = 0; j < 4; ++j) xr[64 * j] = v[j] * rstd * ((const f32x4*)g_final)[ln + 64 * j]; } }
}

extern "C" void kernel_launch(void* const* d_in, const int* in_sizes, int n_in, void* d_out, int out_size, void* d_ws, size_t ws_size, hipStream_t stream) {
    static int grid = 0;
    if (grid == 0) {
        if (n_in != 20 || in_sizes[0] != MLAT * DM || out_size != MLAT * DM || ws_size < WS_END) { fprintf(stderr, "kernel_launch: unexpected shapes / workspace (n_in %d, ws %zu)\n", n_in, ws_size); grid = -1; return; }
        int dev = 0, cus = 0, per_cu = 0;
        (void)hipGetDevice(&dev); (void)hipDeviceGetAttribute(&cus, hipDeviceAttributeMultiprocessorCount, dev);
        if (hipFuncSetAttribute((const void*)fwd_megakernel, hipFuncAttributeMaxDynamicSharedMemorySize, LDS_BYTES) != hipSuccess) { fprintf(stderr, "kernel_launch: hipFuncSetAttribute failed\n"); grid = -1; return; }
        if (hipOccupancyMaxActiveBlocksPerMultiprocessor(&per_cu, (const void*)fwd_megakernel, 512, LDS_BYTES) != hipSuccess || per_cu < 1) { fprintf(stderr, "kernel_launch: occupancy query says %d\n", per_cu); grid = -1; return; }
        grid = cus;
    }
    if (grid < 0) return;
    if (hipMemsetAsync((char*)d_ws + WS_CTL, 0, CTL_BYTES, stream) != hipSuccess) { fprintf(stderr, "kernel_launch: memset failed\n"); return; }
    Args a{};
    for (int i = 0; i < 20; ++i) a.in[i] = (const float*)d_in[i];
    a.out = (float*)d_out; a.ws = (unsigned char*)d_ws;
    void* args[] = {&a};
    hipError_t e = hipLaunchCooperativeKernel((const void*)fwd_megakernel, dim3(grid), dim3(512), args, LDS_BYTES, stream);
    if (e != hipSuccess) fprintf(stderr, "cooperative launch failed: %s (grid %d)\n", hipGetErrorString(e), grid);
}
```

Measured before the change: 1.363 ms.

## Store residual streams in bf16, software-pipeline MLA attention, reorder in-proj tiles

Intermediate residual streams (x_mid, and the output before the final norm) are now kept in bf16 workspace buffers rather than fp32 in the output buffer. This cuts the HBM traffic of the gate-residual epilogues and the norm passes. The MLA attention loop is restructured into a two-tile software pipeline so QK^T of one tile overlaps softmax and PV of the previous one, and one rotary Q fragment is moved from registers into LDS. The input-projection GEMM gets a custom per-batch tile ordering, and the retention state accumulation is split across two accumulators with batched LDS reads. Probe repetition macros are also added. Rounding the residual to bf16 adds precision risk.

Result: faster. 1.308 ms (-4.0%).

```diff
diff --git a/kernel.hip b/kernel.hip
--- a/kernel.hip
+++ b/kernel.hip
@@ -11,7 +11,7 @@
 constexpr int C_RQ = 0, C_RK = 256, C_RV = 512, C_RG = 1024, C_CQ = 1536, C_CKV = 1920, C_KPE = 2176;
 constexpr size_t MiB = 1u << 20;
 constexpr size_t WS_MOD = 0, WS_ROPE = MiB / 2, WS_WIN = 1 * MiB, WS_WUQ = 6 * MiB, WS_WUKV = 7 * MiB, WS_WOUT = 8 * MiB, WS_W1 = 10 * MiB, WS_W2 = 18 * MiB;
-constexpr size_t WS_SSQ = 26 * MiB, WS_ST = 34 * MiB, WS_HN = 66 * MiB, WS_P = 138 * MiB, WS_Q = 300 * MiB, WS_KV = 354 * MiB, WS_CTL = 426 * MiB, CTL_BYTES = 16384, WS_END = 427 * MiB;
+constexpr size_t WS_SSQ = 26 * MiB, WS_ST = 34 * MiB, WS_HN = 66 * MiB, WS_P = 138 * MiB, WS_Q = 300 * MiB, WS_KV = 354 * MiB, WS_CTL = 426 * MiB, CTL_BYTES = 16384, WS_XMB = 427 * MiB, WS_END = 491 * MiB;
 constexpr size_t WS_HID = WS_P;
 static_assert(WS_P + (size_t)MALL * NINP * 2 <= WS_Q && WS_Q + (size_t)MALL * NQ * 2 <= WS_KV && WS_KV + (size_t)MALL * NKV * 2 <= WS_CTL && WS_HID + (size_t)MLAT * DFF * 2 <= WS_CTL, "ws map");
 static_assert(WS_HN + (size_t)MALL * DM * 2 <= WS_P && WS_ST + (size_t)NB * 4 * 16 * 128 * 128 * 2 <= WS_HN && WS_SSQ + (size_t)MALL * 24 * 4 <= WS_ST, "ws map 2");
@@ -21,7 +21,7 @@
 #define ATT_SDEPTH 1
 #endif
 #ifndef ATT_NQREG
-#define ATT_NQREG 12
+#define ATT_NQREG 11
 #endif
 namespace pg8 {
 #define PG8_LAS __attribute__((address_space(3)))
@@ -51,6 +51,20 @@
     __device__ __forceinline__ void done(const Unit&) const {}
 };
 
+
+struct InProjOrder {
+    int G, c;
+    __host__ __device__ void init(int G_, int c_) { G = G_; c = c_; }
+    __host__ __device__ bool next(int i, Unit& u) const {
+        const long L = (long)i * G + c; if (L >= 1280) return false;
+        int wgid = (int)L; { const int q = 1280 / NXCD, xcd = wgid % NXCD, off = wgid / NXCD; wgid = xcd * q + off; }
+        const int b = wgid / 80; int r = wgid % 80, pn, pw;
+        if (r < 54) { pn = r / 9; pw = r % 9; } else if (r < 62) { pn = 6; pw = 1 + (r - 54); } else { r -= 62; pn = 7 + r / 9; pw = r % 9; }
+        u.pm = b * 9 + pw; u.pn = pn; return true;
+    }
+    __device__ __forceinline__ void a_ready(const Unit&) const {}
+    __device__ __forceinline__ void done(const Unit&) const {}
+};
 __device__ __forceinline__ unsigned cvt_pk_bf16(float lo, float hi) { unsigned r; asm volatile("v_cvt_pk_bf16_f32 %0, %1, %2" : "=v"(r) : "v"(lo), "v"(hi)); return r; }
 typedef float f32x2 __attribute__((ext_vector_type(2)));
 __device__ __forceinline__ void store8(bf16_t* p, const f32x4 v0, const f32x4 v1) {
@@ -122,9 +136,9 @@
                 asm volatile("" ::: "memory"); }
     }
 };
-struct EpiGateRes {
+template <bool BASE_BF16> struct EpiGateRes {
     static constexpr bool PERM = true, AFTER_DRAIN = false;
-    const float* base; float* out; const float* gate;
+    const void* base; bf16_t* out; const float* gate;
     __device__ __forceinline__ void operator()(const f32x4 (&acc)[2][2][4][2], const Unit& u, int wr, int wc, int fr, int fq) const {
         const int row0 = u.pm * BM + wr * 64 + fr, b = u.pm >> 3;
 #pragma unroll
@@ -134,9 +148,12 @@
 #pragma unroll
             for (int ai = 0; ai < 2; ++ai)
 #pragma unroll
-                for (int m = 0; m < 4; ++m) { const size_t off = (size_t)(row0 + ai * HALF + m * 16) * DM + col0;
-                    const f32x4 x0 = *(const f32x4*)(base + off), x1 = *(const f32x4*)(base + off + 4);
-                    *(f32x4*)(out + off) = x0 + g0 * acc[ai][bj][m][0]; *(f32x4*)(out + off + 4) = x1 + g1 * acc[ai][bj][m][1]; }
+                for (int m = 0; m < 4; ++m) { const size_t off = (size_t)(row0 + ai * HALF + m * 16) * DM + col0; f32x4 x0, x1;
+                    if (BASE_BF16) { const u32x4 w = *(const u32x4*)((const bf16_t*)base + off);
+                        x0 = (f32x4){__uint_as_float(w.x << 16), __uint_as_float(w.x & 0xffff0000u), __uint_as_float(w.y << 16), __uint_as_float(w.y & 0xffff0000u)};
+                        x1 = (f32x4){__uint_as_float(w.z << 16), __uint_as_float(w.z & 0xffff0000u), __uint_as_float(w.w << 16), __uint_as_float(w.w & 0xffff0000u)}; }
+                    else { x0 = *(const f32x4*)((const float*)base + off); x1 = *(const f32x4*)((const float*)base + off + 4); }
+                    store8(out + off, x0 + g0 * acc[ai][bj][m][0], x1 + g1 * acc[ai][bj][m][1]); }
         }
     }
 };
@@ -292,7 +309,9 @@
 constexpr int SDEPTH = ATT_SDEPTH;
 constexpr int SHM_V = 16384, SHM_K = 24576;
 constexpr int LDQ = NQ, LDK = NKV, LDP = NINP, LDO = DM;
-constexpr int SHM_ATTN = 2 * SHM_V + 2 * SHM_K + NW * 64 * 4;
+constexpr int NQREG = ATT_NQREG, NQL = 12 - NQREG;
+constexpr int SHM_QPE = 2 * SHM_V + 2 * SHM_K + NW * 64 * 4, SHM_ATTN = SHM_QPE + NW * NQL * 64 * 16;
+static_assert(NQREG >= 8 && NQREG <= 12, "only rotary fragments are parked");
 #define KSWZ(row, colB) ((row) * 384 + ((colB) ^ (((row) & 7) << 4)))
 #define SBAR() __builtin_amdgcn_sched_barrier(0)
 __device__ __forceinline__ int crow(int r, int hi) { return (r & 3) + 8 * (r >> 2) + 4 * hi; }
@@ -327,14 +346,15 @@
   l_reg = l_reg * alpha + ps;
   PK4(p0, 0, pa0); PK4(p0, 8, pa1); PK4(p1, 0, pa2); PK4(p1, 8, pa3);
 }
-__device__ __forceinline__ void qkt(f32x16& p0, f32x16& p1, const bf16* Ks, const bf16x8* qr, int r32, int hi) {
+__device__ __forceinline__ void qkt(f32x16& p0, f32x16& p1, const bf16* Ks, const bf16x8* qr, const bf16x8* qpe, int r32, int hi) {
   p0 = f32x16{}; p1 = f32x16{};
 #pragma unroll
   for (int d0 = 0; d0 < 12; ++d0) { int cb = (d0 * 16 + hi * 8) * 2;
     bf16x8 b0 = *reinterpret_cast<const bf16x8*>((const char*)Ks + KSWZ(r32, cb));
     bf16x8 b1 = *reinterpret_cast<const bf16x8*>((const char*)Ks + KSWZ(32 + r32, cb));
-    p0 = __builtin_amdgcn_mfma_f32_32x32x16_bf16(b0, qr[d0], p0, 0, 0, 0);
-    p1 = __builtin_amdgcn_mfma_f32_32x32x16_bf16(b1, qr[d0], p1, 0, 0, 0); }
+    const bf16x8 qf = d0 < NQREG ? qr[d0 < NQREG ? d0 : 0] : qpe[(d0 < NQREG ? 0 : d0 - NQREG) * 64];
+    p0 = __builtin_amdgcn_mfma_f32_32x32x16_bf16(b0, qf, p0, 0, 0, 0);
+    p1 = __builtin_amdgcn_mfma_f32_32x32x16_bf16(b1, qf, p1, 0, 0, 0); }
 }
 __device__ __forceinline__ int v_st(int k, int c) { const int kk = (k & ~0xC) | ((k & 4) << 1) | ((k & 8) >> 1); return ((kk >> 3) * 4 + (c >> 5)) * 512 + ((kk & 7) * 32 + (c & 31)) * 2; }
 __device__ __forceinline__ int v_rd_base(int lane) { return ((lane & 3) << 3) | (((lane >> 2) & 3) << 6) | (((lane >> 4) & 1) << 5) | (((lane >> 5) & 1) << 8); }
@@ -361,7 +381,7 @@
   const int tid = tid_, wid = tid >> 6, lane = tid & 63, r32 = lane & 31, hi = lane >> 5;
   bf16* V_lds = (bf16*)lds; bf16* K_lds = (bf16*)(lds + 2 * SHM_V);
   float* ws = (float*)(lds + 2 * SHM_V + 2 * SHM_K) + wid * 64; float* li_l = ws; float* al_l = ws + 32;
-  float m_reg = -1e30f, l_reg = 0; f32x16 o[4] = {}; bf16x8 qr[12];
+  float m_reg = -1e30f, l_reg = 0; f32x16 o[4] = {}; bf16x8 qr[NQREG]; bf16x8* qpe = (bf16x8*)(lds + SHM_QPE) + wid * (NQL * 64) + lane;
   const bf16* Qw = Qb + (long)(wid * QBLK + r32) * LDQ + hi * 8;
   float qrs; { const float* s = ssqq + (long)(wid * QBLK + r32) * 24; const f32x4 a = *(const f32x4*)s, b = *(const f32x4*)(s + 4), c = *(const f32x4*)(s + 8);
     qrs = rsqrtf((((a[0] + a[1]) + (a[2] + a[3])) + ((b[0] + b[1]) + (b[2] + b[3])) + ((c[0] + c[1]) + (c[2] + c[3]))) * (1.f / QL) + EPS); }
@@ -373,31 +393,47 @@
       const float x0 = bf2f(raw[0]) * qrs, x1 = bf2f(raw[1]) * qrs, x2 = bf2f(raw[2]) * qrs, x3 = bf2f(raw[3]) * qrs, x4 = bf2f(raw[4]) * qrs, x5 = bf2f(raw[5]) * qrs, x6 = bf2f(raw[6]) * qrs, x7 = bf2f(raw[7]) * qrs;
       u32x4 w = {cvtpk(x0 * ca[0] - x1 * ca[1], x1 * ca[0] + x0 * ca[1]), cvtpk(x2 * ca[2] - x3 * ca[3], x3 * ca[2] + x2 * ca[3]),
                  cvtpk(x4 * cb_[0] - x5 * cb_[1], x5 * cb_[0] + x4 * cb_[1]), cvtpk(x6 * cb_[2] - x7 * cb_[3], x7 * cb_[2] + x6 * cb_[3])};
-      qr[8 + d0] = *reinterpret_cast<bf16x8*>(&w); } }
+      if (8 + d0 < NQREG) qr[8 + d0 < NQREG ? 8 + d0 : 0] = *reinterpret_cast<bf16x8*>(&w); else qpe[(8 + d0 < NQREG ? 0 : 8 + d0 - NQREG) * 64] = *reinterpret_cast<bf16x8*>(&w); } }
   const int sr = tid >> 4, sc = (tid & 15) * 8, vst0 = v_st(sr, sc), vst1 = v_st(32 + sr, sc);
   const int pr = tid >> 3, pc = (tid & 7) * 8;
   const int vb0 = (int)(uintptr_t)V_lds + v_rd_base(lane);
-  bf16x8 vs0, vs1, ks0, ks1, kp;
-#define SLOAD(k0) do { vs0 = ld8(&Vh[(long)((k0) + sr) * LDK + sc]); vs1 = ld8(&Vh[(long)((k0) + 32 + sr) * LDK + sc]); \
-    ks0 = ld8(&Kh[(long)((k0) + sr) * LDK + sc]); ks1 = ld8(&Kh[(long)((k0) + 32 + sr) * LDK + sc]); kp = ld8(&Pe[(long)((k0) + pr) * LDP + pc]); } while (0)
-#define SWRITE(b) do { *(bf16x8*)((char*)V_lds + (b) * SHM_V + vst0) = vs0; *(bf16x8*)((char*)V_lds + (b) * SHM_V + vst1) = vs1; const int kc = sc * 2; \
-    *(bf16x8*)((char*)K_lds + (b) * SHM_K + KSWZ(sr, kc)) = ks0; *(bf16x8*)((char*)K_lds + (b) * SHM_K + KSWZ(32 + sr, kc)) = ks1;                  \
-    *(bf16x8*)((char*)K_lds + (b) * SHM_K + KSWZ(pr, 256 + pc * 2)) = kp; } while (0)
+  struct { bf16x8 vs0, vs1, ks0, ks1, kp; } sr_[SDEPTH];
+#define SLOAD(i, k0) do { sr_[i].vs0 = ld8(&Vh[(long)((k0) + sr) * LDK + sc]); sr_[i].vs1 = ld8(&Vh[(long)((k0) + 32 + sr) * LDK + sc]); \
+    sr_[i].ks0 = ld8(&Kh[(long)((k0) + sr) * LDK + sc]); sr_[i].ks1 = ld8(&Kh[(long)((k0) + 32 + sr) * LDK + sc]); sr_[i].kp = ld8(&Pe[(long)((k0) + pr) * LDP + pc]); } while (0)
+#define SWRITE(b, i) do { *(bf16x8*)((char*)V_lds + (b) * SHM_V + vst0) = sr_[i].vs0;          \
+    *(bf16x8*)((char*)V_lds + (b) * SHM_V + vst1) = sr_[i].vs1; int kc = sc * 2;               \
+    *(bf16x8*)((char*)K_lds + (b) * SHM_K + KSWZ(sr, kc)) = sr_[i].ks0;                       \
+    *(bf16x8*)((char*)K_lds + (b) * SHM_K + KSWZ(32 + sr, kc)) = sr_[i].ks1;                  \
+    *(bf16x8*)((char*)K_lds + (b) * SHM_K + KSWZ(pr, 256 + pc * 2)) = sr_[i].kp; } while (0)
+#define SWAIT() do { if constexpr (SDEPTH == 2) asm volatile("s_waitcnt vmcnt(5)" ::: "memory"); else asm volatile("s_waitcnt vmcnt(0)" ::: "memory"); } while (0)
 #define RESC(a) do { if (__any((a) < 1.f)) { if (hi == 0) al_l[r32] = (a); asm volatile("s_waitcnt lgkmcnt(0)" ::: "memory"); \
     for (int d = 0; d < 4; ++d) for (int r = 0; r < 16; ++r) o[d][r] *= al_l[crow(r, hi)]; } } while (0)
-  const int NT = seq / KVBLK;
-  SLOAD(0); asm volatile("s_waitcnt vmcnt(0)" ::: "memory"); SWRITE(0); SLOAD(KVBLK); __syncthreads();
-  for (int j = 0; j < NT; ++j) {
-    const int bs = j & 1;
-    f32x16 p0, p1; float mn, al; bf16x8 pa0, pa1, pa2, pa3;
-    qkt(p0, p1, (const bf16*)((const char*)K_lds + bs * SHM_K), qr, r32, hi);
-    partialSM(p0, p1, m_reg, mn, al);
-    RESC(al);
-    finishSM(p0, p1, al, l_reg, pa0, pa1, pa2, pa3); SBAR();
-    pv_d0(o, vb0 + bs * SHM_V, pa0, pa1, pa2, pa3);
-    if (j + 1 < NT) { SWRITE(bs ^ 1); if (j + 2 < NT) SLOAD((j + 2) * KVBLK); }
-    __syncthreads();
+  f32x16 pA0, pA1, pB0, pB1; float mnA, mnB, alA, alB; bf16x8 pa0, pa1, pa2, pa3; const int NT = seq / KVBLK;
+  constexpr int SE = 0, SO = SDEPTH - 1;
+  SLOAD(SE, 0); asm volatile("s_waitcnt vmcnt(0)" ::: "memory"); SWRITE(0, SE); __syncthreads();
+  qkt(pA0, pA1, K_lds, qr, qpe, r32, hi); partialSM(pA0, pA1, m_reg, mnA, alA);
+  SLOAD(SO, KVBLK); if constexpr (SDEPTH == 2) { if (2 < NT) SLOAD(SE, 2 * KVBLK); }
+  SWAIT(); SWRITE(1, SO); __syncthreads();
+  for (int j = 1; j + 1 < NT; j += 2) {
+    SBAR(); qkt(pB0, pB1, (bf16*)((char*)K_lds + SHM_K), qr, qpe, r32, hi);
+    finishSM(pA0, pA1, alA, l_reg, pa0, pa1, pa2, pa3); SBAR();
+    SLOAD(SO, (j + SDEPTH) * KVBLK); SBAR();
+    pv_d0(o, vb0, pa0, pa1, pa2, pa3); partialSM(pB0, pB1, m_reg, mnB, alB);
+    __syncthreads(); SWAIT(); SWRITE(0, SE);
+    RESC(alB); __syncthreads();
+    SBAR(); qkt(pA0, pA1, K_lds, qr, qpe, r32, hi);
+    finishSM(pB0, pB1, alB, l_reg, pa0, pa1, pa2, pa3); SBAR();
+    if (SDEPTH == 1 || j + 3 < NT) SLOAD(SE, (j + 1 + SDEPTH) * KVBLK); SBAR();
+    pv_d0(o, vb0 + (int)SHM_V, pa0, pa1, pa2, pa3); partialSM(pA0, pA1, m_reg, mnA, alA);
+    __syncthreads(); SWAIT(); SWRITE(1, SO);
+    RESC(alA); __syncthreads();
   }
+  SBAR(); qkt(pB0, pB1, (bf16*)((char*)K_lds + SHM_K), qr, qpe, r32, hi);
+  finishSM(pA0, pA1, alA, l_reg, pa0, pa1, pa2, pa3); SBAR();
+  pv_d0(o, vb0, pa0, pa1, pa2, pa3); partialSM(pB0, pB1, m_reg, mnB, alB);
+  __syncthreads(); RESC(alB);
+  finishSM(pB0, pB1, alB, l_reg, pa0, pa1, pa2, pa3); SBAR();
+  pv_d0(o, vb0 + (int)SHM_V, pa0, pa1, pa2, pa3);
   if (hi == 0) li_l[r32] = l_reg; asm volatile("s_waitcnt lgkmcnt(0)" ::: "memory");
   float rli[16];
 #pragma unroll
@@ -406,8 +442,10 @@
 #pragma unroll
   for (int r = 0; r < 16; ++r) { int orow = crow(r, hi);
     for (int d0 = 0; d0 < 4; ++d0) Ow[(long)orow * LDO + d0 * 32 + r32] = __float2bfloat16(o[d0][r] * rli[r]); }
+  __syncthreads();
 #undef SLOAD
 #undef SWRITE
+#undef SWAIT
 #undef RESC
 }
 
@@ -444,15 +482,20 @@
     if (s >= 2) { const int n = dir == 0 ? s - 2 : 17 - s; R1_STORE(n); }
 #pragma unroll
     for (int r = 0; r < 16; ++r) acc[r] *= decay128;
-#define R1_STEP(KT, KS) do { const s16x4 al = tr_read<(KT) * 16384 + v_rd_off(0, KS, 0)>(ka), ah = tr_read<(KT) * 16384 + v_rd_off(0, KS, 1)>(ka); \
-      const s16x4 bl = tr_read<(KT) * 16384 + v_rd_off(0, KS, 0)>(va), bh = tr_read<(KT) * 16384 + v_rd_off(0, KS, 1)>(va); \
-      asm volatile("s_waitcnt lgkmcnt(0)" ::: "memory"); SBAR(); \
-      acc = __builtin_amdgcn_mfma_f32_32x32x16_bf16(PKF(al, ah), PKF(bl, bh), acc, 0, 0, 0); } while (0)
-    R1_STEP(0, 0); R1_STEP(0, 1); R1_STEP(0, 2); R1_STEP(0, 3); R1_STEP(1, 0); R1_STEP(1, 1); R1_STEP(1, 2); R1_STEP(1, 3);
+    { s16x4 al[8], ah[8], bl[8], bh[8];
+#define R1_RD(I, KT, KS) al[I] = tr_read<(KT) * 16384 + v_rd_off(0, KS, 0)>(ka); ah[I] = tr_read<(KT) * 16384 + v_rd_off(0, KS, 1)>(ka); bl[I] = tr_read<(KT) * 16384 + v_rd_off(0, KS, 0)>(va); bh[I] = tr_read<(KT) * 16384 + v_rd_off(0, KS, 1)>(va)
+      R1_RD(0, 0, 0); R1_RD(1, 0, 1); R1_RD(2, 0, 2); R1_RD(3, 0, 3); R1_RD(4, 1, 0); R1_RD(5, 1, 1); R1_RD(6, 1, 2); R1_RD(7, 1, 3);
+      asm volatile("s_waitcnt lgkmcnt(0)" ::: "memory"); SBAR();
+      f32x16 acc2 = {};
+#pragma unroll
+      for (int I = 0; I < 8; I += 2) { acc = __builtin_amdgcn_mfma_f32_32x32x16_bf16(PKF(al[I], ah[I]), PKF(bl[I], bh[I]), acc, 0, 0, 0);
+        acc2 = __builtin_amdgcn_mfma_f32_32x32x16_bf16(PKF(al[I + 1], ah[I + 1]), PKF(bl[I + 1], bh[I + 1]), acc2, 0, 0, 0); }
+#pragma unroll
+      for (int r = 0; r < 16; ++r) acc[r] += acc2[r]; }
     __syncthreads();
   }
   { const int n = dir == 0 ? 15 : 0; R1_STORE(n); }
-#undef R1_STEP
+#undef R1_RD
 #undef R1_LOAD
 #undef R1_STORE
 #undef R1_ROWBASE
@@ -650,12 +693,53 @@
 #else
 #define GSYNC() xcd_barrier(xbar)
 #endif
+#ifndef PROBE_P0_REP
+#define PROBE_P0_REP 1
+#endif
+#ifndef PROBE_P1_REP
+#define PROBE_P1_REP 1
+#endif
+#ifndef PROBE_P2_REP
+#define PROBE_P2_REP 1
+#endif
+#ifndef PROBE_P3G_REP
+#define PROBE_P3G_REP 1
+#endif
+#ifndef PROBE_P5_REP
+#define PROBE_P5_REP 1
+#endif
+#ifndef PROBE_P6_REP
+#define PROBE_P6_REP 1
+#endif
+#ifndef PROBE_P7_REP
+#define PROBE_P7_REP 1
+#endif
 #ifndef PROBE_ATT_REP
 #define PROBE_ATT_REP 1
 #endif
+#ifndef PROBE_R1_REP
+#define PROBE_R1_REP 1
+#endif
 #ifndef PROBE_RET_REP
 #define PROBE_RET_REP 1
 #endif
+__device__ __forceinline__ void norm_mod_row_bf(const bf16r* __restrict__ xrow, const float* __restrict__ g, const float* __restrict__ sh, const float* __restrict__ sc, bf16r* __restrict__ orow, int lane) {
+    float v[2][8]; float s = 0.f;
+#pragma unroll
+    for (int j = 0; j < 2; ++j) { const v4u w = *(const v4u*)(xrow + 8 * lane + 512 * j);
+        v[j][0] = __uint_as_float(w.x << 16); v[j][1] = __uint_as_float(w.x & 0xffff0000u); v[j][2] = __uint_as_float(w.y << 16); v[j][3] = __uint_as_float(w.y & 0xffff0000u);
+        v[j][4] = __uint_as_float(w.z << 16); v[j][5] = __uint_as_float(w.z & 0xffff0000u); v[j][6] = __uint_as_float(w.w << 16); v[j][7] = __uint_as_float(w.w & 0xffff0000u);
+#pragma unroll
+        for (int e = 0; e < 8; ++e) s += v[j][e] * v[j][e]; }
+    const float rstd = rsqrtf(wave_sum(s) * (1.f / DM) + EPS);
+#pragma unroll
+    for (int j = 0; j < 2; ++j) { const int c0 = 8 * lane + 512 * j; float y[8];
+#pragma unroll
+        for (int h = 0; h < 2; ++h) { const f32x4 gg = *(const f32x4*)(g + c0 + 4 * h), hh = *(const f32x4*)(sh + c0 + 4 * h), cc = *(const f32x4*)(sc + c0 + 4 * h);
+#pragma unroll
+            for (int e = 0; e < 4; ++e) y[4 * h + e] = (v[j][4 * h + e] * rstd * gg[e]) * (cc[e] + 1.f) + hh[e]; }
+        v4u o; o.x = pk2(y[0], y[1]); o.y = pk2(y[2], y[3]); o.z = pk2(y[4], y[5]); o.w = pk2(y[6], y[7]); *(v4u*)(orow + c0) = o; }
+}
 struct Args { const float* in[20]; float* out; unsigned char* ws; };
 __global__ void __launch_bounds__(512, 2) fwd_megakernel(Args a) {
     extern __shared__ __attribute__((aligned(16))) unsigned char lds[];
@@ -668,7 +752,7 @@
     float* mod = (float*)(ws + WS_MOD); float* rope = (float*)(ws + WS_ROPE); float* ssq = (float*)(ws + WS_SSQ);
     bf16r *WinT = (bf16r*)(ws + WS_WIN), *WuqT = (bf16r*)(ws + WS_WUQ), *WukvT = (bf16r*)(ws + WS_WUKV), *WoutT = (bf16r*)(ws + WS_WOUT), *W1T = (bf16r*)(ws + WS_W1), *W2T = (bf16r*)(ws + WS_W2);
     bf16r *HN = (bf16r*)(ws + WS_HN), *P = (bf16r*)(ws + WS_P), *Q = (bf16r*)(ws + WS_Q), *KV = (bf16r*)(ws + WS_KV), *ST = (bf16r*)(ws + WS_ST), *HID = (bf16r*)(ws + WS_HID);
-    bf16r *Y = HN, *H2 = HN;
+    bf16r *Y = HN, *H2 = HN, *XOB = HN, *XMB = (bf16r*)(ws + WS_XMB);
     PG8_LAS unsigned char* ldsl = (PG8_LAS unsigned char*)lds;
     volatile LAS unsigned* xst = (volatile LAS unsigned*)((LAS unsigned char*)lds + LDS_BYTES - 64);
     if (tid < 16) xst[tid] = 0u;
@@ -676,6 +760,7 @@
     const XcdBarrier xbar = xcd_barrier_post((unsigned*)(ws + WS_CTL), xst);
 
 #if !defined(NO_P0)
+    for (int rep_ = 0; rep_ < PROBE_P0_REP; ++rep_) {
     if (bx < 96) {
         int tid = threadIdx.x, lane = tid & 63; LAUNDER_V(tid); LAUNDER_V(lane);
         float* sl = (float*)lds; float* red = (float*)(lds + 17 * 1024 * 4);
@@ -715,24 +800,28 @@
         for (int i = bx * 512 + tid; i < SEQ * 32; i += G * 512) { const int t = i >> 5, j = i & 31; const float pos = (float)(j < 16 ? (t >> 6) : (t & 63));
             const float freq = powf(10000.f, -(float)(j & 15) / 16.f); const float ang = pos * freq; rope[2 * i] = cosf(ang); rope[2 * i + 1] = sinf(ang); }
     }
+    }
 #endif
     grid.sync();
+    for (int rep_ = 0; rep_ < PROBE_P1_REP; ++rep_)
     { int gw1 = gw, ln = lane; LAUNDER_S(gw1); LAUNDER_V(ln);
     for (int row = gw1; row < MALL; row += NGW) { const int b = row / TOK, j = row % TOK;
         const float* src = j < CTXL ? ctx + ((size_t)b * CTXL + j) * DM : x + ((size_t)b * SEQ + (j - CTXL)) * DM; const float* md = mod + (size_t)(j < CTXL ? 16 : b) * 6144;
         norm_mod_row(src, g_attn, md, md + 1024, HN + (size_t)row * DM, ln); } }
     GSYNC();
 #if !defined(NO_GEMM)
-    { pg8::Gemm g{HN, WinT, MALL, NINP, DM, DM}; pg8::StaticOrder S; S.init(MALL, NINP, G, bx);
+    for (int rep_ = 0; rep_ < PROBE_P2_REP; ++rep_)
+    { pg8::Gemm g{HN, WinT, MALL, NINP, DM, DM}; pg8::InProjOrder S; S.init(G, bx);
       pg8::EpiInProj E{P, ssq, rope};
-      pg8::gemm_phase<pg8::EpiInProj, pg8::StaticOrder, true, true>(ldsl, g, S, E); }
+      pg8::gemm_phase<pg8::EpiInProj, pg8::InProjOrder, true, true>(ldsl, g, S, E); }
 #endif
     GSYNC();
 #if !defined(NO_R1)
-    for (int rep = 0; rep < PROBE_RET_REP; ++rep)
+    for (int rep = 0; rep < PROBE_R1_REP; ++rep)
     if (bx < 128) att::ret_states(bx, (const att::bf16*)P, (att::bf16*)ST, dec_f, dec_b, (char*)lds);
 #endif
 #if !defined(NO_GUQ)
+    for (int rep_ = 0; rep_ < PROBE_P3G_REP; ++rep_) {
     { pg8::Gemm g{P + C_CQ, WuqT, MALL, NQ, QL, NINP}; pg8::StaticOrder S; S.init(MALL, NQ, G, bx);
       pg8::EpiUpQ E{Q};
       pg8::gemm_phase<pg8::EpiUpQ, pg8::StaticOrder, true, true>(ldsl, g, S, E); }
@@ -742,6 +831,7 @@
       pg8::EpiUpKV E{KV, ssq};
       pg8::gemm_phase<pg8::EpiUpKV, pg8::StaticOrder, true, true>(ldsl, g, S, E); }
 #endif
+    }
     GSYNC();
 #if !defined(NO_ATT)
     for (int rep = 0; rep < PROBE_ATT_REP; ++rep)
@@ -758,16 +848,19 @@
 #endif
     GSYNC();
 #if !defined(NO_GOUT)
+    for (int rep_ = 0; rep_ < PROBE_P5_REP; ++rep_)
     { pg8::Gemm g{Y, WoutT, MLAT, DM, DM, DM}; pg8::StaticOrder S; S.init(MLAT, DM, G, bx);
-      pg8::EpiGateRes E{x, a.out, mod + 2048};
-      pg8::gemm_phase<pg8::EpiGateRes, pg8::StaticOrder, true, true>(ldsl, g, S, E); }
+      pg8::EpiGateRes<false> E{x, XMB, mod + 2048};
+      pg8::gemm_phase<pg8::EpiGateRes<false>, pg8::StaticOrder, true, true>(ldsl, g, S, E); }
 #endif
     GSYNC();
+    for (int rep_ = 0; rep_ < PROBE_P6_REP; ++rep_)
     { int gw1 = gw, ln = lane; LAUNDER_S(gw1); LAUNDER_V(ln);
     for (int row = gw1; row < MLAT; row += NGW) { const float* md = mod + (size_t)(row / SEQ) * 6144;
-        norm_mod_row(a.out + (size_t)row * DM, g_ffn, md + 3072, md + 4096, H2 + (size_t)row * DM, ln); } }
+        norm_mod_row_bf(XMB + (size_t)row * DM, g_ffn, md + 3072, md + 4096, H2 + (size_t)row * DM, ln); } }
     GSYNC();
 #if !defined(NO_GFF1)
+    for (int rep_ = 0; rep_ < PROBE_P7_REP; ++rep_)
     { pg8::Gemm g{H2, W1T, MLAT, DFF, DM, DM}; pg8::StaticOrder S; S.init(MLAT, DFF, G, bx);
       pg8::EpiRelu2 E{HID};
       pg8::gemm_phase<pg8::EpiRelu2, pg8::StaticOrder, true, true>(ldsl, g, S, E); }
@@ -775,17 +868,25 @@
     GSYNC();
 #if !defined(NO_GFF2)
     { pg8::Gemm g{HID, W2T, MLAT, DM, DFF, DFF}; pg8::StaticOrder S; S.init(MLAT, DM, G, bx);
-      pg8::EpiGateRes E{a.out, a.out, mod + 5120};
-      pg8::gemm_phase<pg8::EpiGateRes, pg8::StaticOrder, true, true>(ldsl, g, S, E); }
+      pg8::EpiGateRes<true> E{XMB, XOB, mod + 5120};
+      pg8::gemm_phase<pg8::EpiGateRes<true>, pg8::StaticOrder, true, true>(ldsl, g, S, E); }
 #endif
     GSYNC();
     { int gw1 = gw, ln = lane; LAUNDER_S(gw1); LAUNDER_V(ln);
-    for (int row = gw1; row < MLAT; row += NGW) { f32x4* xr = (f32x4*)(a.out + (size_t)row * DM) + ln; f32x4 v[4]; float s = 0.f;
-#pragma unroll
-        for (int j = 0; j < 4; ++j) { v[j] = xr[64 * j]; s += (v[j][0] * v[j][0] + v[j][1] * v[j][1]) + (v[j][2] * v[j][2] + v[j][3] * v[j][3]); }
+    for (int row = gw1; row < MLAT; row += NGW) { const bf16r* xrow = XOB + (size_t)row * DM; float v[2][8]; float s = 0.f;
+#pragma unroll
+        for (int j = 0; j < 2; ++j) { const v4u w = *(const v4u*)(xrow + 8 * ln + 512 * j);
+            v[j][0] = __uint_as_float(w.x << 16); v[j][1] = __uint_as_float(w.x & 0xffff0000u); v[j][2] = __uint_as_float(w.y << 16); v[j][3] = __uint_as_float(w.y & 0xffff0000u);
+            v[j][4] = __uint_as_float(w.z << 16); v[j][5] = __uint_as_float(w.z & 0xffff0000u); v[j][6] = __uint_as_float(w.w << 16); v[j][7] = __uint_as_float(w.w & 0xffff0000u);
+#pragma unroll
+            for (int e = 0; e < 8; ++e) s += v[j][e] * v[j][e]; }
         const float rstd = rsqrtf(wave_sum(s) * (1.f / DM) + EPS);
 #pragma unroll
-        for (int j = 0; j < 4; ++j) xr[64 * j] = v[j] * rstd * ((const f32x4*)g_final)[ln + 64 * j]; } }
+        for (int j = 0; j < 2; ++j) { const int c0 = 8 * ln + 512 * j; float* op = a.out + (size_t)row * DM + c0;
+#pragma unroll
+            for (int h = 0; h < 2; ++h) { const f32x4 gg = *(const f32x4*)(g_final + c0 + 4 * h);
+                *(f32x4*)(op + 4 * h) = (f32x4){v[j][4 * h] * rstd * gg[0], v[j][4 * h + 1] * rstd * gg[1], v[j][4 * h + 2] * rstd * gg[2], v[j][4 * h + 3] * rstd * gg[3]}; } }
+    } }
 }
 
 extern "C" void kernel_launch(void* const* d_in, const int* in_sizes, int n_in, void* d_out, int out_size, void* d_ws, size_t ws_size, hipStream_t stream) {
```
